# Optimization experiments

Measured on AMD Instinct MI355X. Metric: run time of the kernel, lower is better.

Reference implementation:

```python
import math
import jax, jax.numpy as jnp
from jax import lax
import numpy as np


D_MODEL = 1024
BATCH = 8
SEQ = 4096
DEPTH = 2

GRID_W = 64
CTX_LEN = 256
N_MIXERS = 4
GROUP_WIDTH = D_MODEL // N_MIXERS
MIX_WIDTH = N_MIXERS * GROUP_WIDTH
Q_BLOCK = 128
CHUNK = 128
ROPE_THETA = 10000.0
NORM_EPS = 1e-6
FFN_RES = 0.5
D_FF = ((8 * D_MODEL // 3 + 127) // 128) * 128
N_MOD = 9

A_HEADS = 4
A_V_DIM = GROUP_WIDTH // A_HEADS
A_QK_DIM = A_V_DIM // 2
B_HEADS = 4
B_KV_HEADS = 2
B_HEAD_DIM = GROUP_WIDTH // B_HEADS
C_GROUPS = 4
C_GROUP_DIM = GROUP_WIDTH // C_GROUPS
D_HEADS = 4
D_V_DIM = GROUP_WIDTH // D_HEADS
D_NOPE_DIM = D_V_DIM
D_ROPE_DIM = D_V_DIM // 2
D_Q_RANK = D_MODEL // 4
D_KV_RANK = D_MODEL // 8

IN_SIZES = (A_HEADS * 2 * A_QK_DIM, A_HEADS * 2 * A_QK_DIM, A_HEADS * A_V_DIM,
            B_HEADS * B_HEAD_DIM, B_KV_HEADS * B_HEAD_DIM, B_KV_HEADS * B_HEAD_DIM,
            GROUP_WIDTH, GROUP_WIDTH,
            D_Q_RANK, D_KV_RANK, D_ROPE_DIM)
IN_WIDTH = (2 * A_HEADS * 2 * A_QK_DIM + A_HEADS * A_V_DIM + B_HEADS * B_HEAD_DIM
            + 2 * B_KV_HEADS * B_HEAD_DIM + 2 * GROUP_WIDTH + D_Q_RANK + D_KV_RANK + D_ROPE_DIM)


def rms_norm(x, g):
    xf = x.astype(jnp.float32)
    y = xf * lax.rsqrt(jnp.mean(xf * xf, axis=-1, keepdims=True) + NORM_EPS)
    return (y * g.astype(jnp.float32)).astype(x.dtype)


def layer_norm(x, g, b):
    xf = x.astype(jnp.float32)
    mu = jnp.mean(xf, axis=-1, keepdims=True)
    xc = xf - mu
    y = xc * lax.rsqrt(jnp.mean(xc * xc, axis=-1, keepdims=True) + NORM_EPS)
    return (y * g.astype(jnp.float32) + b.astype(jnp.float32)).astype(x.dtype)


def split_cols(p, sizes):
    idx = [int(i) for i in np.cumsum(sizes)[:-1]]
    return jnp.split(p, idx, axis=-1)


def swiglu(h, w1, w2):
    g, u = jnp.split(h @ w1, 2, axis=-1)
    return (jax.nn.silu(g) * u) @ w2


def lambda_init(layer_idx):
    return 0.8 - 0.6 * math.exp(-0.3 * layer_idx)


def axial_rope_tables(n_rows, rot_dim):
    rows = jnp.repeat(jnp.arange(n_rows, dtype=jnp.float32), GRID_W)
    cols = jnp.tile(jnp.arange(GRID_W, dtype=jnp.float32), n_rows)
    axis_dim = rot_dim // 2
    inv_freq = ROPE_THETA ** (-jnp.arange(0, axis_dim, 2, dtype=jnp.float32) / axis_dim)
    ang_r = rows[:, None] * inv_freq[None, :]
    ang_c = cols[:, None] * inv_freq[None, :]
    return (jnp.cos(ang_r), jnp.sin(ang_r), jnp.cos(ang_c), jnp.sin(ang_c))


def apply_rope_axis(x, cos, sin):
    half = x.shape[-1] // 2
    shp = (1, x.shape[1]) + (1,) * (x.ndim - 3) + (half,)
    cos = cos.reshape(shp)
    sin = sin.reshape(shp)
    xf = x.astype(jnp.float32)
    x1, x2 = xf[..., :half], xf[..., half:]
    return jnp.concatenate([x1 * cos - x2 * sin, x2 * cos + x1 * sin], axis=-1).astype(x.dtype)


def apply_rope_2d(x, tabs):
    cr, sr, cc, sc = tabs
    a = x.shape[-1] // 2
    return jnp.concatenate([apply_rope_axis(x[..., :a], cr, sr),
                            apply_rope_axis(x[..., a:], cc, sc)], axis=-1)


def sweep_query_blocks(fn, q):
    b, s = q.shape[:2]
    nb = s // Q_BLOCK
    qb = jnp.moveaxis(q.reshape((b, nb, Q_BLOCK) + q.shape[2:]), 1, 0)
    out = jnp.moveaxis(lax.map(fn, qb), 0, 1)
    return out.reshape((b, s) + out.shape[3:])


def diff_core(q, k, v, lam, scale):
    s = jnp.einsum('bqhmd,bkhmd->bhmqk', q, k).astype(jnp.float32) * scale
    p = jax.nn.softmax(s, axis=-1)
    w = p[:, :, 0] - lam * p[:, :, 1]
    return jnp.einsum('bhqk,bkhd->bqhd', w.astype(v.dtype), v)


def gqa_core(q, k, v, scale):
    s = jnp.einsum('bqhgd,bkhd->bhgqk', q, k).astype(jnp.float32) * scale
    p = jax.nn.softmax(s, axis=-1).astype(v.dtype)
    return jnp.einsum('bhgqk,bkhd->bqhgd', p, v)


def diff_attention_group(pc, pl, lam_vecs, g_subln, lam_init, rope, need_ctx):
    def heads(q, k, v):
        b, s = q.shape[:2]
        return (q.reshape(b, s, A_HEADS, 2, A_QK_DIM), k.reshape(b, s, A_HEADS, 2, A_QK_DIM),
                v.reshape(b, s, A_HEADS, A_V_DIM))
    qc, kc, vc = heads(*pc)
    ql, kl, vl = heads(*pl)
    ql = apply_rope_2d(ql, rope)
    kl = apply_rope_2d(kl, rope)
    lv = lam_vecs.astype(jnp.float32)
    lam = jnp.exp(jnp.sum(lv[0] * lv[1])) - jnp.exp(jnp.sum(lv[2] * lv[3])) + lam_init
    scale = A_QK_DIM ** -0.5
    k_all = jnp.concatenate([kc, kl], axis=1)
    v_all = jnp.concatenate([vc, vl], axis=1)
    o_lat = sweep_query_blocks(lambda qb: diff_core(qb, k_all, v_all, lam, scale), ql)

    def finish(o):
        b, s = o.shape[:2]
        return (rms_norm(o, g_subln) * (1.0 - lam_init)).reshape(b, s, A_HEADS * A_V_DIM)
    o_ctx = finish(diff_core(qc, kc, vc, lam, scale)) if need_ctx else None
    return o_ctx, finish(o_lat)


def gqa_group(pc, pl, g_qn, g_kn, rope, need_ctx):
    def heads(q, k, v):
        b, s = q.shape[:2]
        q = rms_norm(q.reshape(b, s, B_HEADS, B_HEAD_DIM), g_qn)
        k = rms_norm(k.reshape(b, s, B_KV_HEADS, B_HEAD_DIM), g_kn)
        return q, k, v.reshape(b, s, B_KV_HEADS, B_HEAD_DIM)
    qc, kc, vc = heads(*pc)
    ql, kl, vl = heads(*pl)
    ql = apply_rope_2d(ql, rope)
    kl = apply_rope_2d(kl, rope)
    n_rep = B_HEADS // B_KV_HEADS

    def group(q):
        return q.reshape(q.shape[:2] + (B_KV_HEADS, n_rep, B_HEAD_DIM))

    def flat(o):
        return o.reshape(o.shape[:2] + (B_HEADS * B_HEAD_DIM,))
    scale = B_HEAD_DIM ** -0.5
    k_all = jnp.concatenate([kc, kl], axis=1)
    v_all = jnp.concatenate([vc, vl], axis=1)
    o_lat = sweep_query_blocks(lambda qb: gqa_core(qb, k_all, v_all, scale), group(ql))
    o_ctx = flat(gqa_core(group(qc), kc, vc, scale)) if need_ctx else None
    return o_ctx, flat(o_lat)


def chunk_gmlp(u, v, w_sp, b_sp, ln_g, ln_b):
    u = jax.nn.gelu(u)
    v = layer_norm(jax.nn.gelu(v), ln_g, ln_b)
    b, s, _ = v.shape
    vr = v.reshape(b, s // CHUNK, CHUNK, C_GROUPS, C_GROUP_DIM)
    mixed = jnp.einsum('gpq,bnqgc->bnpgc', w_sp, vr) + b_sp.T[None, None, :, :, None]
    return u * mixed.reshape(b, s, C_GROUPS * C_GROUP_DIM)


def mla_group(pc, pl, g_qa, w_uq, g_kva, w_ukv, rope, need_ctx):
    def expand(cq, ckv, kr):
        b, s = cq.shape[:2]
        q = (rms_norm(cq, g_qa) @ w_uq).reshape(b, s, D_HEADS, D_NOPE_DIM + D_ROPE_DIM)
        kv = (rms_norm(ckv, g_kva) @ w_ukv).reshape(b, s, D_HEADS, D_NOPE_DIM + D_V_DIM)
        return (q[..., :D_NOPE_DIM], q[..., D_NOPE_DIM:], kv[..., :D_NOPE_DIM],
                kv[..., D_NOPE_DIM:], kr[:, :, None, :])

    def assemble(qn, qr, kn, kr):
        q = jnp.concatenate([qn, qr], axis=-1)[:, :, :, None, :]
        k = jnp.concatenate([kn, jnp.broadcast_to(kr, kn.shape[:3] + (D_ROPE_DIM,))], axis=-1)
        return q, k
    qn_c, qr_c, kn_c, v_c, kr_c = expand(*pc)
    qn_l, qr_l, kn_l, v_l, kr_l = expand(*pl)
    qr_l = apply_rope_2d(qr_l, rope)
    kr_l = apply_rope_2d(kr_l, rope)
    q_c, k_c = assemble(qn_c, qr_c, kn_c, kr_c)
    q_l, k_l = assemble(qn_l, qr_l, kn_l, kr_l)
    scale = (D_NOPE_DIM + D_ROPE_DIM) ** -0.5

    def flat(o):
        return o.reshape(o.shape[:2] + (D_HEADS * D_V_DIM,))
    k_all = jnp.concatenate([k_c, k_l], axis=1)
    v_all = jnp.concatenate([v_c, v_l], axis=1)
    o_lat = sweep_query_blocks(lambda qb: gqa_core(qb, k_all, v_all, scale), q_l)
    o_ctx = flat(gqa_core(q_c, k_c, v_c, scale)) if need_ctx else None
    return o_ctx, flat(o_lat)


def trunk_layer(x_ctx, x_lat, mod_ctx, mod_lat, params, ropes, lam_init, need_ctx):
    (g_pre, g_post, w_ffn1_in, w_ffn1_out, w_ffn2_in, w_ffn2_out, w_in, w_out,
     lam_vecs, g_subln, g_qnorm, g_knorm, w_spatial, b_spatial, ln_g, ln_b,
     g_q_a, w_uq, g_kv_a, w_ukv) = params
    rope_a, rope_b, rope_d = ropes

    def mod(m, i):
        return m[:, i, None, :]

    def pre(xs, m, j):
        return rms_norm(xs, g_pre[j]) * (1.0 + mod(m, 3 * j + 1)) + mod(m, 3 * j)

    def post(xs, y, m, j, w):
        return xs + w * mod(m, 3 * j + 2) * rms_norm(y, g_post[j])

    x_ctx = post(x_ctx, swiglu(pre(x_ctx, mod_ctx, 0), w_ffn1_in, w_ffn1_out), mod_ctx, 0, FFN_RES)
    x_lat = post(x_lat, swiglu(pre(x_lat, mod_lat, 0), w_ffn1_in, w_ffn1_out), mod_lat, 0, FFN_RES)

    pc = split_cols(pre(x_ctx, mod_ctx, 1) @ w_in, IN_SIZES)
    pl = split_cols(pre(x_lat, mod_lat, 1) @ w_in, IN_SIZES)
    a_c, a_l = diff_attention_group(pc[0:3], pl[0:3], lam_vecs, g_subln, lam_init, rope_a, need_ctx)
    b_c, b_l = gqa_group(pc[3:6], pl[3:6], g_qnorm, g_knorm, rope_b, need_ctx)
    c_l = chunk_gmlp(pl[6], pl[7], w_spatial, b_spatial, ln_g, ln_b)
    d_c, d_l = mla_group(pc[8:11], pl[8:11], g_q_a, w_uq, g_kv_a, w_ukv, rope_d, need_ctx)
    y_lat = jnp.concatenate([a_l, b_l, c_l, d_l], axis=-1) @ w_out
    x_lat = post(x_lat, y_lat, mod_lat, 1, 1.0)

    x_lat = post(x_lat, swiglu(pre(x_lat, mod_lat, 2), w_ffn2_in, w_ffn2_out), mod_lat, 2, FFN_RES)

    if need_ctx:
        c_c = chunk_gmlp(pc[6], pc[7], w_spatial, b_spatial, ln_g, ln_b)
        y_ctx = jnp.concatenate([a_c, b_c, c_c, d_c], axis=-1) @ w_out
        x_ctx = post(x_ctx, y_ctx, mod_ctx, 1, 1.0)
        x_ctx = post(x_ctx, swiglu(pre(x_ctx, mod_ctx, 2), w_ffn2_in, w_ffn2_out), mod_ctx, 2, FFN_RES)
    return x_ctx, x_lat


def setup_inputs(seed: int = 0) -> dict:
    key = jax.random.key(seed)
    ks = jax.random.split(key, 26)
    f32 = jnp.float32
    L = DEPTH

    def nrm(k, shape, s):
        return jax.random.normal(k, shape, f32) * s

    def gain(k, shape):
        return 1.0 + 0.05 * jax.random.normal(k, shape, f32)
    return {
        'x': nrm(ks[0], (BATCH, SEQ, D_MODEL), 1.0),
        'c': nrm(ks[1], (BATCH, D_MODEL), 1.0),
        'ctx': nrm(ks[2], (BATCH, CTX_LEN, D_MODEL), 1.0),
        'c_ctx': nrm(ks[3], (D_MODEL,), 1.0),
        'w_ada': nrm(ks[4], (L, D_MODEL, N_MOD * D_MODEL), D_MODEL ** -0.5),
        'b_ada': nrm(ks[5], (L, N_MOD * D_MODEL), 0.02),
        'g_pre': gain(ks[6], (L, 3, D_MODEL)),
        'g_post': gain(ks[7], (L, 3, D_MODEL)),
        'w_ffn1_in': nrm(ks[8], (L, D_MODEL, 2 * D_FF), D_MODEL ** -0.5),
        'w_ffn1_out': nrm(ks[9], (L, D_FF, D_MODEL), D_FF ** -0.5),
        'w_ffn2_in': nrm(ks[10], (L, D_MODEL, 2 * D_FF), D_MODEL ** -0.5),
        'w_ffn2_out': nrm(ks[11], (L, D_FF, D_MODEL), D_FF ** -0.5),
        'w_in': nrm(ks[12], (L, D_MODEL, IN_WIDTH), D_MODEL ** -0.5),
        'w_out': nrm(ks[13], (L, MIX_WIDTH, D_MODEL), MIX_WIDTH ** -0.5),
        'lam_vecs': nrm(ks[14], (L, 4, A_QK_DIM), 0.1),
        'g_subln': gain(ks[15], (L, A_V_DIM)),
        'g_qnorm': gain(ks[16], (L, B_HEAD_DIM)),
        'g_knorm': gain(ks[17], (L, B_HEAD_DIM)),
        'w_spatial': nrm(ks[18], (L, C_GROUPS, CHUNK, CHUNK), CHUNK ** -0.5),
        'b_spatial': gain(ks[19], (L, C_GROUPS, CHUNK)),
        'ln_g': gain(ks[20], (L, GROUP_WIDTH)),
        'ln_b': nrm(ks[21], (L, GROUP_WIDTH), 0.02),
        'g_q_a': gain(ks[22], (L, D_Q_RANK)),
        'w_uq': nrm(ks[23], (L, D_Q_RANK, D_HEADS * (D_NOPE_DIM + D_ROPE_DIM)), D_Q_RANK ** -0.5),
        'g_kv_a': gain(ks[24], (L, D_KV_RANK)),
        'w_ukv': nrm(ks[25], (L, D_KV_RANK, D_HEADS * (D_NOPE_DIM + D_V_DIM)), D_KV_RANK ** -0.5),
    }


def reference(x, c, ctx, c_ctx, w_ada, b_ada, g_pre, g_post, w_ffn1_in, w_ffn1_out,
              w_ffn2_in, w_ffn2_out, w_in, w_out, lam_vecs, g_subln, g_qnorm, g_knorm,
              w_spatial, b_spatial, ln_g, ln_b, g_q_a, w_uq, g_kv_a, w_ukv):
    n_rows = x.shape[1] // GRID_W
    ropes = (axial_rope_tables(n_rows, A_QK_DIM),
             axial_rope_tables(n_rows, B_HEAD_DIM),
             axial_rope_tables(n_rows, D_ROPE_DIM))
    x_ctx, x_lat = ctx, x
    for l in range(DEPTH):
        mod_lat = (jax.nn.silu(c) @ w_ada[l] + b_ada[l]).reshape(c.shape[0], N_MOD, D_MODEL)
        mod_ctx = (jax.nn.silu(c_ctx)[None, :] @ w_ada[l] + b_ada[l]).reshape(1, N_MOD, D_MODEL)
        params = (g_pre[l], g_post[l], w_ffn1_in[l], w_ffn1_out[l], w_ffn2_in[l], w_ffn2_out[l],
                  w_in[l], w_out[l], lam_vecs[l], g_subln[l], g_qnorm[l], g_knorm[l],
                  w_spatial[l], b_spatial[l], ln_g[l], ln_b[l],
                  g_q_a[l], w_uq[l], g_kv_a[l], w_ukv[l])
        x_ctx, x_lat = trunk_layer(x_ctx, x_lat, mod_ctx, mod_lat, params, ropes,
                                   lambda_init(l), l < DEPTH - 1)
    return x_lat
```

## Files before the change

### kernel.hip

```cpp
#include <hip/hip_runtime.h>
#include <hip/hip_cooperative_groups.h>
#include <stdint.h>
#include <cstdio>
namespace cg = cooperative_groups;

#ifndef MULTI_LAUNCH
#define MULTI_LAUNCH 0
#endif

typedef unsigned short bf16_t;
using bf16x8 = __attribute__((ext_vector_type(8))) short;
using f32x16 = __attribute__((ext_vector_type(16))) float;
using u32x4 = __attribute__((ext_vector_type(4))) unsigned;
using u32x2 = __attribute__((ext_vector_type(2))) unsigned;

#define DI __device__ __forceinline__
#define MFMA32(a, b, c) __builtin_amdgcn_mfma_f32_32x32x16_bf16((a), (b), (c), 0, 0, 0)

constexpr int NT = 4352;
constexpr int NB = 8;
constexpr int MROWS = NB * NT;
constexpr int DM = 1024;
constexpr int DFF = 2816;
constexpr int NIN = 2304;
constexpr int NTHREADS = 512;
constexpr float EPS = 1e-6f;
constexpr float LOG2E = 1.4426950408889634f;

constexpr size_t OFF_W1 = 0;
constexpr size_t OFF_W2 = 5767168;
constexpr size_t OFF_W3 = 8650752;
constexpr size_t OFF_W4 = 14417920;
constexpr size_t OFF_WIN = 17301504;
constexpr size_t OFF_WOUT = 19660800;
constexpr size_t OFF_WUQ = 20709376;
constexpr size_t OFF_WUKV = 20840448;
constexpr size_t OFF_WSP = 20905984;
constexpr size_t LAYER_W = 20971520;

constexpr size_t QA_OFF = 0;
constexpr size_t KA_OFF = 8912896;
constexpr size_t VAT_OFF = 17825792;
constexpr size_t QB_OFF = 26738688;
constexpr size_t KB_OFF = 35651584;
constexpr size_t VBT_OFF = 40108032;
constexpr size_t QD_OFF = 44564480;
constexpr size_t KD_OFF = 57933824;
constexpr size_t VDT_OFF = 71303168;

struct Params {
  const float *x, *c, *ctx, *c_ctx, *w_ada, *b_ada, *g_pre, *g_post, *w_ffn1_in, *w_ffn1_out, *w_ffn2_in,
      *w_ffn2_out, *w_in, *w_out, *lam_vecs, *g_subln, *g_qnorm, *g_knorm, *w_spatial, *b_spatial, *ln_g, *ln_b,
      *g_q_a, *w_uq, *g_kv_a, *w_ukv;
  float* out;
  bf16_t* wts;
  float* mods;
  float* rope;
  float* xctx;
  bf16_t* h;
  bf16_t* r1;
  bf16_t* r2;
  unsigned* bar;
  int phase_lo, phase_hi;
};

DI int otid() { int t = threadIdx.x; asm volatile("" : "+v"(t)); return t; }
DI float bf2f(bf16_t v) { return __uint_as_float(((unsigned)v) << 16); }
DI bf16_t f2bf(float f) { __bf16 b = (__bf16)f; return __builtin_bit_cast(unsigned short, b); }
DI unsigned pack2(float a, float b) {
  unsigned r;
  asm("v_cvt_pk_bf16_f32 %0, %1, %2" : "=v"(r) : "v"(a), "v"(b));
  return r;
}
DI float max3f(float a, float b, float c) {
  float r;
  asm("v_max3_f32 %0, %1, %2, %3" : "=v"(r) : "v"(a), "v"(b), "v"(c));
  return r;
}
DI int crow(int e, int hh) { return (e & 3) + 8 * (e >> 2) + 4 * hh; }
DI float wave_sum(float v) {
#pragma unroll
  for (int o = 32; o >= 1; o >>= 1) v += __shfl_xor(v, o);
  return v;
}
DI float gelu_tanh(float x) {
  float u = 0.7978845608028654f * (x + 0.044715f * x * x * x);
  return 0.5f * x * (1.f + tanhf(u));
}
DI float silu(float x) { return x / (1.f + __expf(-x)); }

DI void convert_tile(const float* __restrict__ src, int K, int N, int mode, bf16_t* __restrict__ dst, int kt, int nt,
                     float* tile) {
  const int tid = otid();
  {
    const int kl = tid >> 4, n4 = (tid & 15) * 4;
    const int np = nt * 64 + n4;
    int sc = np;
    if (mode == 1) {
      int j = (np >> 7) & 1, tl = np >> 8, cc = np & 127;
      sc = j * DFF + tl * 128 + cc;
    }
    const bool valid = (mode == 1) || (np < N);
#pragma unroll
    for (int half = 0; half < 2; ++half) {
      int k = kl + 32 * half;
      float4 v = make_float4(0.f, 0.f, 0.f, 0.f);
      if (valid) v = *(const float4*)(src + (size_t)(kt * 64 + k) * N + sc);
      float* tp = tile + k * 65 + n4;
      tp[0] = v.x; tp[1] = v.y; tp[2] = v.z; tp[3] = v.w;
    }
  }
  __syncthreads();
  {
    const int nl = tid >> 3, kc = (tid & 7) * 8;
    u32x4 o;
#pragma unroll
    for (int j = 0; j < 4; ++j) o[j] = pack2(tile[(kc + 2 * j) * 65 + nl], tile[(kc + 2 * j + 1) * 65 + nl]);
    *(u32x4*)(dst + (size_t)(nt * 64 + nl) * K + kt * 64 + kc) = o;
  }
  __syncthreads();
}

DI void phase_setup(const Params& p, char* smem, int bid, int nblk) {
  const int tid = otid();
  constexpr int PER_LAYER = 5120;
  constexpr int N_CONV = 2 * PER_LAYER;
  constexpr int N_MOD = 288;
  const int total = N_CONV + N_MOD + 1;
  for (int it = bid; it < total; it += nblk) {
    if (it < N_CONV) {
      const int l = it / PER_LAYER;
      int i = it - l * PER_LAYER;
      bf16_t* wl = p.wts + (size_t)l * LAYER_W;
      float* tile = (float*)smem;
      if (i < 1408) { convert_tile(p.w_ffn1_in + (size_t)l * DM * 2 * DFF, DM, 2 * DFF, 1, wl + OFF_W1, i / 88, i % 88, tile); continue; }
      i -= 1408;
      if (i < 704) { convert_tile(p.w_ffn1_out + (size_t)l * DFF * DM, DFF, DM, 0, wl + OFF_W2, i / 16, i % 16, tile); continue; }
      i -= 704;
      if (i < 1408) { convert_tile(p.w_ffn2_in + (size_t)l * DM * 2 * DFF, DM, 2 * DFF, 1, wl + OFF_W3, i / 88, i % 88, tile); continue; }
      i -= 1408;
      if (i < 704) { convert_tile(p.w_ffn2_out + (size_t)l * DFF * DM, DFF, DM, 0, wl + OFF_W4, i / 16, i % 16, tile); continue; }
      i -= 704;
      if (i < 576) { convert_tile(p.w_in + (size_t)l * DM * 2208, DM, 2208, 0, wl + OFF_WIN, i / 36, i % 36, tile); continue; }
      i -= 576;
      if (i < 256) { convert_tile(p.w_out + (size_t)l * DM * DM, DM, DM, 0, wl + OFF_WOUT, i / 16, i % 16, tile); continue; }
      i -= 256;
      if (i < 32) { convert_tile(p.w_uq + (size_t)l * 256 * 384, 256, 384, 0, wl + OFF_WUQ, i / 8, i % 8, tile); continue; }
      i -= 32;
      if (i < 16) { convert_tile(p.w_ukv + (size_t)l * 128 * 512, 128, 512, 0, wl + OFF_WUKV, i / 8, i % 8, tile); continue; }
      i -= 16;
      {
        const float* s = p.w_spatial + (size_t)l * 65536 + (size_t)i * 4096;
        bf16_t* d = wl + OFF_WSP + (size_t)i * 4096;
        for (int e = tid; e < 4096; e += NTHREADS) d[e] = f2bf(s[e]);
      }
    } else if (it < N_CONV + N_MOD) {
      const int m = it - N_CONV;
      const int l = m / 144, cg64 = m % 144;
      float* s = (float*)smem;
      float* red = (float*)(smem + 36864);
      for (int e = tid; e < 9 * 1024; e += NTHREADS) {
        int b = e >> 10, k = e & 1023;
        float v = (b < 8) ? p.c[b * 1024 + k] : p.c_ctx[k];
        s[e] = silu(v);
      }
      __syncthreads();
      const int w = tid >> 6, lane = tid & 63;
      const int col = cg64 * 64 + lane;
      float acc[9];
#pragma unroll
      for (int b = 0; b < 9; ++b) acc[b] = 0.f;
      const float* wp = p.w_ada + (size_t)l * 1024 * 9216 + col;
      for (int k = w * 128; k < w * 128 + 128; ++k) {
        float wv = wp[(size_t)k * 9216];
#pragma unroll
        for (int b = 0; b < 9; ++b) acc[b] += s[b * 1024 + k] * wv;
      }
#pragma unroll
      for (int b = 0; b < 9; ++b) red[(w * 9 + b) * 64 + lane] = acc[b];
      __syncthreads();
      for (int e = tid; e < 9 * 64; e += NTHREADS) {
        int b = e >> 6, ln = e & 63;
        float t = 0.f;
#pragma unroll
        for (int ww = 0; ww < 8; ++ww) t += red[(ww * 9 + b) * 64 + ln];
        int cc = cg64 * 64 + ln;
        p.mods[((size_t)l * 9 + b) * 9216 + cc] = t + p.b_ada[(size_t)l * 9216 + cc];
      }
      __syncthreads();
    } else {
      for (int e = tid; e < 64 * 8; e += NTHREADS) {
        int pos = e >> 3, j = e & 7;
        float inv = powf(10000.f, -(float)(2 * j) / 16.f);
        float ang = (float)pos * inv;
        p.rope[e] = cosf(ang);
        p.rope[512 + e] = sinf(ang);
      }
      for (int e = tid; e < 64 * 16; e += NTHREADS) {
        int pos = e >> 4, j = e & 15;
        float inv = powf(10000.f, -(float)(2 * j) / 32.f);
        float ang = (float)pos * inv;
        p.rope[1024 + e] = cosf(ang);
        p.rope[2048 + e] = sinf(ang);
      }
    }
  }
}

DI void phase_rowpass(const Params& p, int bid, int nblk, int l_post, int j_post, float wres, int l_pre,
                              int j_pre, bool src_inputs, bool lat_only) {
  const int tid = otid(); const int lane = tid & 63, w = tid >> 6;
  const int gw = bid * 8 + w, nw = nblk * 8;
  const int nrows = lat_only ? NB * 4096 : MROWS;
  const bf16_t* y = p.r2;
  for (int ri = gw; ri < nrows; ri += nw) {
    int R = lat_only ? ((ri >> 12) * NT + 256 + (ri & 4095)) : ri;
    const int b = R / NT, t = R - b * NT;
    const bool isctx = t < 256;
    const int mrow = isctx ? 8 : b;
    const float* src;
    float* dst;
    if (isctx) {
      size_t o = ((size_t)b * 256 + t) * DM;
      src = src_inputs ? p.ctx + o : p.xctx + o;
      dst = p.xctx + o;
    } else {
      size_t o = ((size_t)b * 4096 + (t - 256)) * DM;
      src = src_inputs ? p.x + o : p.out + o;
      dst = p.out + o;
    }
    float xv[16];
#pragma unroll
    for (int c = 0; c < 4; ++c) {
      float4 v = *(const float4*)(src + c * 256 + lane * 4);
      xv[c * 4 + 0] = v.x; xv[c * 4 + 1] = v.y; xv[c * 4 + 2] = v.z; xv[c * 4 + 3] = v.w;
    }
    if (j_post >= 0) {
      float yv[16];
      float ss = 0.f;
#pragma unroll
      for (int c = 0; c < 4; ++c) {
        u32x2 u = *(const u32x2*)(y + (size_t)R * DM + c * 256 + lane * 4);
        yv[c * 4 + 0] = __uint_as_float(u[0] << 16);
        yv[c * 4 + 1] = __uint_as_float(u[0] & 0xffff0000u);
        yv[c * 4 + 2] = __uint_as_float(u[1] << 16);
        yv[c * 4 + 3] = __uint_as_float(u[1] & 0xffff0000u);
#pragma unroll
        for (int q = 0; q < 4; ++q) ss += yv[c * 4 + q] * yv[c * 4 + q];
      }
      ss = wave_sum(ss);
      const float rstd = rsqrtf(ss * (1.f / DM) + EPS) * wres;
      const float* gate = p.mods + ((size_t)l_post * 9 + mrow) * 9216 + (3 * j_post + 2) * DM;
      const float* gp = p.g_post + ((size_t)l_post * 3 + j_post) * DM;
#pragma unroll
      for (int c = 0; c < 4; ++c) {
        float4 g = *(const float4*)(gate + c * 256 + lane * 4);
        float4 gg = *(const float4*)(gp + c * 256 + lane * 4);
        xv[c * 4 + 0] += g.x * yv[c * 4 + 0] * rstd * gg.x;
        xv[c * 4 + 1] += g.y * yv[c * 4 + 1] * rstd * gg.y;
        xv[c * 4 + 2] += g.z * yv[c * 4 + 2] * rstd * gg.z;
        xv[c * 4 + 3] += g.w * yv[c * 4 + 3] * rstd * gg.w;
        *(float4*)(dst + c * 256 + lane * 4) = make_float4(xv[c * 4 + 0], xv[c * 4 + 1], xv[c * 4 + 2], xv[c * 4 + 3]);
      }
    }
    if (j_pre >= 0) {
      float ss = 0.f;
#pragma unroll
      for (int q = 0; q < 16; ++q) ss += xv[q] * xv[q];
      ss = wave_sum(ss);
      const float rstd = rsqrtf(ss * (1.f / DM) + EPS);
      const float* mb = p.mods + ((size_t)l_pre * 9 + mrow) * 9216;
      const float* shift = mb + (3 * j_pre) * DM;
      const float* scale = mb + (3 * j_pre + 1) * DM;
      const float* gp = p.g_pre + ((size_t)l_pre * 3 + j_pre) * DM;
#pragma unroll
      for (int c = 0; c < 4; ++c) {
        float4 sh = *(const float4*)(shift + c * 256 + lane * 4);
        float4 sc = *(const float4*)(scale + c * 256 + lane * 4);
        float4 gg = *(const float4*)(gp + c * 256 + lane * 4);
        float h0 = xv[c * 4 + 0] * rstd * gg.x * (1.f + sc.x) + sh.x;
        float h1 = xv[c * 4 + 1] * rstd * gg.y * (1.f + sc.y) + sh.y;
        float h2 = xv[c * 4 + 2] * rstd * gg.z * (1.f + sc.z) + sh.z;
        float h3 = xv[c * 4 + 3] * rstd * gg.w * (1.f + sc.w) + sh.w;
        u32x2 o;
        o[0] = pack2(h0, h1);
        o[1] = pack2(h2, h3);
        *(u32x2*)(p.h + (size_t)R * DM + c * 256 + lane * 4) = o;
      }
    }
  }
}

enum { EPI_SWIGLU = 0, EPI_Y = 1, EPI_WIN = 2, EPI_UQ = 3, EPI_UKV = 4 };

DI void gemm_mainloop(const bf16_t* __restrict__ A, int lda, const bf16_t* __restrict__ Bt, int ldb, int K, char* smem,
                      f32x16 (&acc)[4][2]) {
  const int tid = otid(), lane = tid & 63, w = tid >> 6, wm = w >> 2, wn = w & 3, r = lane & 31, hh = lane >> 5;
  const int lc = tid & 7, lr = tid >> 3;
  const bf16_t* ap = A + (size_t)lr * lda + lc * 8;
  const bf16_t* bp = Bt + (size_t)lr * ldb + lc * 8;
  const int st_off = lr * 128 + ((lc ^ ((lr >> 1) & 7)) << 4);
  u32x4 ra[4], rb[4];
#pragma unroll
  for (int i = 0; i < 4; ++i)
#pragma unroll
    for (int j = 0; j < 2; ++j)
#pragma unroll
      for (int e = 0; e < 16; ++e) acc[i][j][e] = 0.f;
  const int nk = K >> 6;
#pragma unroll
  for (int i = 0; i < 4; ++i) {
    ra[i] = *(const u32x4*)(ap + (size_t)i * 64 * lda);
    rb[i] = *(const u32x4*)(bp + (size_t)i * 64 * ldb);
  }
#pragma unroll
  for (int i = 0; i < 4; ++i) {
    *(u32x4*)(smem + st_off + i * 8192) = ra[i];
    *(u32x4*)(smem + 32768 + st_off + i * 8192) = rb[i];
  }
  __syncthreads();
  const int sw = (r >> 1) & 7;
#pragma unroll 1
  for (int kt = 0; kt < nk; ++kt) {
    char* cur = smem + (kt & 1) * 65536;
    const bool more = (kt + 1 < nk);
    if (more) {
      ap += 64;
      bp += 64;
#pragma unroll
      for (int i = 0; i < 4; ++i) {
        ra[i] = *(const u32x4*)(ap + (size_t)i * 64 * lda);
        rb[i] = *(const u32x4*)(bp + (size_t)i * 64 * ldb);
      }
    }
    const char* abase = cur + (wm * 128 + r) * 128;
    const char* bbase = cur + 32768 + (wn * 64 + r) * 128;
#pragma unroll
    for (int ks = 0; ks < 4; ++ks) {
      const int off = (((2 * ks + hh) ^ sw) << 4);
      bf16x8 af[4], bfr[2];
#pragma unroll
      for (int i = 0; i < 4; ++i) af[i] = *(const bf16x8*)(abase + i * 4096 + off);
#pragma unroll
      for (int j = 0; j < 2; ++j) bfr[j] = *(const bf16x8*)(bbase + j * 4096 + off);
#pragma unroll
      for (int i = 0; i < 4; ++i)
#pragma unroll
        for (int j = 0; j < 2; ++j) acc[i][j] = MFMA32(af[i], bfr[j], acc[i][j]);
    }
    if (more) {
      char* nxt = smem + ((kt + 1) & 1) * 65536;
#pragma unroll
      for (int i = 0; i < 4; ++i) {
        *(u32x4*)(nxt + st_off + i * 8192) = ra[i];
        *(u32x4*)(nxt + 32768 + st_off + i * 8192) = rb[i];
      }
    }
    __syncthreads();
  }
}

DI int lat_tile(int i) { return (i >> 4) * 17 + 1 + (i & 15); }

DI void gemm_tile(const Params& p, char* smem, int mode, int layer, const bf16_t* A, int lda, const bf16_t* Bt,
                          int K, int rt, int ct) {
  f32x16 acc[4][2];
  const int row0 = rt * 256, col0 = ct * 256;
  gemm_mainloop(A + (size_t)row0 * lda, lda, Bt + (size_t)col0 * K, K, K, smem, acc);
  const int tid = otid(), lane = tid & 63, w = tid >> 6, wm = w >> 2, wn = w & 3, r = lane & 31, hh = lane >> 5;
  const int rb = row0 + wm * 128, cb = col0 + wn * 64;
  const int b = row0 / NT;
  const int tb = rb - b * NT;
  if (mode == EPI_SWIGLU) {
    bf16_t* act = p.r1;
    const int oc = ct * 128 + wn * 32 + r;
#pragma unroll
    for (int i = 0; i < 4; ++i)
#pragma unroll
      for (int e = 0; e < 16; ++e) {
        float g = acc[i][0][e], u = acc[i][1][e];
        act[(size_t)(rb + i * 32 + crow(e, hh)) * DFF + oc] = f2bf(silu(g) * u);
      }
  } else if (mode == EPI_Y) {
    bf16_t* y = p.r2;
#pragma unroll
    for (int i = 0; i < 4; ++i)
#pragma unroll
      for (int j = 0; j < 2; ++j)
#pragma unroll
        for (int e = 0; e < 16; ++e)
          y[(size_t)(rb + i * 32 + crow(e, hh)) * DM + cb + j * 32 + r] = f2bf(acc[i][j][e]);
  } else if (mode == EPI_WIN) {
    const bool isAv = (cb >= 512 && cb < 768);
    const bool isBv = (cb >= 1152 && cb < 1280);
    if (isAv || isBv) {
      bf16_t* vt;
      if (isAv) vt = p.r2 + VAT_OFF + (size_t)((b * 4 + (cb - 512) / 64) * 64) * NT;
      else vt = p.r2 + VBT_OFF + (size_t)((b * 2 + (cb - 1152) / 64) * 64) * NT;
#pragma unroll
      for (int i = 0; i < 4; ++i)
#pragma unroll
        for (int j = 0; j < 2; ++j)
#pragma unroll
          for (int e4 = 0; e4 < 4; ++e4) {
            u32x2 o;
            o[0] = pack2(acc[i][j][e4 * 4 + 0], acc[i][j][e4 * 4 + 1]);
            o[1] = pack2(acc[i][j][e4 * 4 + 2], acc[i][j][e4 * 4 + 3]);
            int t = tb + i * 32 + 8 * e4 + 4 * hh;
            *(u32x2*)(vt + (size_t)(j * 32 + r) * NT + t) = o;
          }
    } else {
      bf16_t* pp = p.r1;
#pragma unroll
      for (int i = 0; i < 4; ++i)
#pragma unroll
        for (int j = 0; j < 2; ++j)
#pragma unroll
          for (int e = 0; e < 16; ++e)
            pp[(size_t)(rb + i * 32 + crow(e, hh)) * NIN + cb + j * 32 + r] = f2bf(acc[i][j][e]);
    }
  } else if (mode == EPI_UQ) {
    const float scale = 0.10206207261596577f * LOG2E;
    const bool isctx = tb < 256;
#pragma unroll
    for (int j = 0; j < 2; ++j) {
      const int n0 = cb + j * 32;
      if (n0 >= 384) continue;
      const int head = n0 / 96, seg = (n0 % 96) / 32;
      bf16_t* qd = p.r2 + QD_OFF + (size_t)(b * 4 + head) * NT * 96 + seg * 32 + r;
#pragma unroll
      for (int i = 0; i < 4; ++i)
#pragma unroll
        for (int e = 0; e < 16; ++e) {
          float v = acc[i][j][e];
          const int t = tb + i * 32 + crow(e, hh);
          if (seg == 2) {
            float pr = __shfl_xor(v, 8);
            if (!isctx) {
              const int pos = t - 256;
              const int pa = (r & 16) ? (pos & 63) : (pos >> 6);
              const float cs = p.rope[pa * 8 + (r & 7)], sn = p.rope[512 + pa * 8 + (r & 7)];
              v = v * cs + ((r & 8) ? pr : -pr) * sn;
            }
          }
          qd[(size_t)t * 96] = f2bf(v * scale);
        }
    }
  } else {
#pragma unroll
    for (int j = 0; j < 2; ++j) {
      const int n0 = cb + j * 32;
      const int head = n0 >> 7, wseg = n0 & 127;
      if (wseg < 64) {
        bf16_t* kd = p.r2 + KD_OFF + (size_t)(b * 4 + head) * NT * 96 + wseg + r;
#pragma unroll
        for (int i = 0; i < 4; ++i)
#pragma unroll
          for (int e = 0; e < 16; ++e) kd[(size_t)(tb + i * 32 + crow(e, hh)) * 96] = f2bf(acc[i][j][e]);
      } else {
        bf16_t* vt = p.r2 + VDT_OFF + (size_t)((b * 4 + head) * 64 + (wseg - 64) + r) * NT;
#pragma unroll
        for (int i = 0; i < 4; ++i)
#pragma unroll
          for (int e4 = 0; e4 < 4; ++e4) {
            u32x2 o;
            o[0] = pack2(acc[i][j][e4 * 4 + 0], acc[i][j][e4 * 4 + 1]);
            o[1] = pack2(acc[i][j][e4 * 4 + 2], acc[i][j][e4 * 4 + 3]);
            *(u32x2*)(vt + tb + i * 32 + 16 * (e4 >> 1) + 8 * hh + 4 * (e4 & 1)) = o;
          }
      }
    }
  }
}


using f32x4 = __attribute__((ext_vector_type(4))) float;
typedef __attribute__((address_space(3))) unsigned lds_u32;
DI int lds_byte8(int r, int c) {
  int st = (r >> 4) * 2 + (c >> 5), rr = r & 15, cc = c & 31, ob = rr * 64 + cc * 2;
  return st * 1024 + (ob ^ (((ob >> 9) & 1) << 5));
}
DI void stage_rc8(int b, int& R, int& C) {
  int st = b / 1024, sb = b % 1024, swz = sb ^ (((sb >> 9) & 1) << 5);
  R = (st >> 1) * 16 + swz / 64;
  C = (st & 1) * 32 + (swz % 64) / 2;
}
#define G8_HT 16384
#define G8_SA(b, h) (smem + ((b) * 2 + (h)) * G8_HT)
#define G8_SB(b, h) (smem + (4 + (b) * 2 + (h)) * G8_HT)
#define G8_STAGE(P, BASE, goff0, goff1, ld, br, kt)                                                              \
  do {                                                                                                            \
    const bf16_t* _g = (BASE) + (size_t)(br) * (ld) + (size_t)(kt) * 64;                                          \
    __builtin_amdgcn_global_load_lds((const unsigned*)(_g + goff0), (lds_u32*)((P) + tid * 16), 16, 0, 0);        \
    __builtin_amdgcn_global_load_lds((const unsigned*)(_g + goff1), (lds_u32*)((P) + tid * 16 + 8192), 16, 0, 0); \
  } while (0)
#define G8_LDA(dst, b, h)                                                                                 \
  _Pragma("unroll") for (int m = 0; m < 4; ++m) _Pragma("unroll") for (int k = 0; k < 2; ++k) dst[m][k] = \
      *(const bf16x8*)(G8_SA(b, h) + lds_byte8(wr * 64 + m * 16 + fr, k * 32 + fq * 8))
#define G8_LDB(dst, b, h)                                                                                 \
  _Pragma("unroll") for (int n = 0; n < 2; ++n) _Pragma("unroll") for (int k = 0; k < 2; ++k) dst[n][k] = \
      *(const bf16x8*)(G8_SB(b, h) + lds_byte8(wc * 32 + n * 16 + fr, k * 32 + fq * 8))
#define G8_MMA(ai, bj, AT, BX)                                                                         \
  do {                                                                                                 \
    __builtin_amdgcn_s_setprio(1);                                                                     \
    _Pragma("unroll") for (int m = 0; m < 4; ++m) _Pragma("unroll") for (int n = 0; n < 2; ++n)        \
        _Pragma("unroll") for (int k = 0; k < 2; ++k) acc[ai][bj][m][n] =                              \
            __builtin_amdgcn_mfma_f32_16x16x32_bf16(AT[m][k], BX[n][k], acc[ai][bj][m][n], 0, 0, 0);   \
    __builtin_amdgcn_s_setprio(0);                                                                     \
  } while (0)
#define G8_WAIT_V(n) asm volatile("s_waitcnt vmcnt(" #n ")" ::: "memory")
#define G8_WAIT_L(n) asm volatile("s_waitcnt lgkmcnt(" #n ")" ::: "memory")
#define G8_BAR __builtin_amdgcn_s_barrier()
#define G8_SCHED __builtin_amdgcn_sched_barrier(0)

DI void gemm8_mainloop(const bf16_t* __restrict__ A, int lda, const bf16_t* __restrict__ Bt, int ldb, int K,
                       __attribute__((address_space(3))) char* smem, f32x4 (&acc)[2][2][4][2]) {
  const int tid = otid();
  const int wid = tid >> 6, lane = tid & 63, wr = wid >> 2, wc = wid & 3, fr = lane & 15, fq = lane >> 4;
  int r0, c0, r1, c1;
  stage_rc8(tid * 16, r0, c0);
  stage_rc8(tid * 16 + 8192, r1, c1);
  const int ga0 = r0 * lda + c0, ga1 = r1 * lda + c1, gb0 = r0 * ldb + c0, gb1 = r1 * ldb + c1;
#pragma unroll
  for (int a = 0; a < 2; ++a)
#pragma unroll
    for (int b = 0; b < 2; ++b)
#pragma unroll
      for (int m = 0; m < 4; ++m)
#pragma unroll
        for (int n = 0; n < 2; ++n) acc[a][b][m][n] = (f32x4){0.f, 0.f, 0.f, 0.f};
  bf16x8 At[4][2], B0[2][2], B1[2][2];
  const int nt = K >> 6;
  G8_WAIT_V(0);
  G8_STAGE(G8_SB(0, 0), Bt, gb0, gb1, ldb, 0, 0);
  G8_STAGE(G8_SA(0, 0), A, ga0, ga1, lda, 0, 0);
  G8_STAGE(G8_SB(0, 1), Bt, gb0, gb1, ldb, 128, 0);
  G8_STAGE(G8_SA(0, 1), A, ga0, ga1, lda, 128, 0);
  if (wr == 1) G8_BAR;
  G8_WAIT_V(4); G8_BAR;
  G8_STAGE(G8_SB(1, 0), Bt, gb0, gb1, ldb, 0, 1);
  G8_STAGE(G8_SA(1, 0), A, ga0, ga1, lda, 0, 1);
  G8_STAGE(G8_SB(1, 1), Bt, gb0, gb1, ldb, 128, 1);
  G8_WAIT_V(6); G8_BAR;
#pragma unroll 1
  for (int t = 0; t < nt - 2; t += 2) {
    G8_LDB(B0, 0, 0); G8_SCHED; G8_LDA(At, 0, 0); G8_STAGE(G8_SA(1, 1), A, ga0, ga1, lda, 128, t + 1);
    G8_WAIT_L(8); G8_BAR; G8_WAIT_L(0); G8_MMA(0, 0, At, B0); G8_BAR; G8_SCHED;
    G8_LDB(B1, 0, 1); G8_STAGE(G8_SB(0, 0), Bt, gb0, gb1, ldb, 0, t + 2);
    G8_BAR; G8_WAIT_L(0); G8_MMA(0, 1, At, B1); G8_BAR;
    G8_LDA(At, 0, 1); G8_STAGE(G8_SA(0, 0), A, ga0, ga1, lda, 0, t + 2);
    G8_BAR; G8_WAIT_L(0); G8_MMA(1, 0, At, B0); G8_BAR; G8_SCHED;
    G8_STAGE(G8_SB(0, 1), Bt, gb0, gb1, ldb, 128, t + 2);
    G8_WAIT_V(6); G8_BAR; G8_MMA(1, 1, At, B1); G8_BAR;
    G8_LDB(B0, 1, 0); G8_SCHED; G8_LDA(At, 1, 0); G8_STAGE(G8_SA(0, 1), A, ga0, ga1, lda, 128, t + 2);
    G8_WAIT_L(8); G8_BAR; G8_WAIT_L(0); G8_MMA(0, 0, At, B0); G8_BAR; G8_SCHED;
    G8_LDB(B1, 1, 1); G8_STAGE(G8_SB(1, 0), Bt, gb0, gb1, ldb, 0, t + 3);
    G8_BAR; G8_WAIT_L(0); G8_MMA(0, 1, At, B1); G8_BAR;
    G8_LDA(At, 1, 1); G8_STAGE(G8_SA(1, 0), A, ga0, ga1, lda, 0, t + 3);
    G8_BAR; G8_WAIT_L(0); G8_MMA(1, 0, At, B0); G8_BAR; G8_SCHED;
    G8_STAGE(G8_SB(1, 1), Bt, gb0, gb1, ldb, 128, t + 3);
    G8_WAIT_V(6); G8_BAR; G8_MMA(1, 1, At, B1); G8_BAR;
  }
  {
    G8_LDB(B0, 0, 0); G8_LDA(At, 0, 0); G8_STAGE(G8_SA(1, 1), A, ga0, ga1, lda, 128, nt - 1);
    G8_BAR; G8_WAIT_L(0); G8_MMA(0, 0, At, B0); G8_BAR;
    G8_LDB(B1, 0, 1); G8_BAR; G8_WAIT_L(0); G8_MMA(0, 1, At, B1); G8_BAR;
    G8_LDA(At, 0, 1); G8_WAIT_V(4); G8_BAR; G8_WAIT_L(0); G8_MMA(1, 0, At, B0); G8_MMA(1, 1, At, B1); G8_BAR;
  }
  {
    G8_LDB(B0, 1, 0); G8_LDA(At, 1, 0); G8_WAIT_V(2); G8_BAR; G8_WAIT_L(0); G8_MMA(0, 0, At, B0); G8_BAR;
    G8_LDB(B1, 1, 1); G8_WAIT_V(0); G8_BAR; G8_WAIT_L(0); G8_MMA(0, 1, At, B1); G8_BAR;
    G8_LDA(At, 1, 1); G8_BAR; G8_WAIT_L(0); G8_MMA(1, 0, At, B0); G8_MMA(1, 1, At, B1); G8_BAR;
  }
  if (wr == 0) G8_BAR;
}

DI void gemm8_tile(const Params& p, char* smem_g, int mode, const bf16_t* A, int lda, const bf16_t* Bt, int K, int rt,
                   int ct) {
  f32x4 acc[2][2][4][2];
  const int row0 = rt * 256, col0 = ct * 256;
  gemm8_mainloop(A + (size_t)row0 * lda, lda, Bt + (size_t)col0 * K, K, K,
                 (__attribute__((address_space(3))) char*)smem_g, acc);
  const int tid = otid();
  const int wid = tid >> 6, lane = tid & 63, wr = wid >> 2, wc = wid & 3, fr = lane & 15, fq = lane >> 4;
  const int b = row0 / NT;
  const int rw = row0 + wr * 64 + fq * 4;
  if (mode == EPI_SWIGLU) {
    bf16_t* act = p.r1;
#pragma unroll
    for (int ai = 0; ai < 2; ++ai)
#pragma unroll
      for (int m = 0; m < 4; ++m)
#pragma unroll
        for (int n = 0; n < 2; ++n)
#pragma unroll
          for (int j = 0; j < 4; ++j) {
            float g = acc[ai][0][m][n][j], u = acc[ai][1][m][n][j];
            act[(size_t)(rw + ai * 128 + m * 16 + j) * DFF + ct * 128 + wc * 32 + n * 16 + fr] = f2bf(silu(g) * u);
          }
  } else if (mode == EPI_Y) {
    bf16_t* y = p.r2;
#pragma unroll
    for (int ai = 0; ai < 2; ++ai)
#pragma unroll
      for (int bj = 0; bj < 2; ++bj)
#pragma unroll
        for (int m = 0; m < 4; ++m)
#pragma unroll
          for (int n = 0; n < 2; ++n)
#pragma unroll
            for (int j = 0; j < 4; ++j)
              y[(size_t)(rw + ai * 128 + m * 16 + j) * DM + col0 + bj * 128 + wc * 32 + n * 16 + fr] =
                  f2bf(acc[ai][bj][m][n][j]);
  } else {
    const int tw16 = row0 - b * NT + wr * 64 + (((fq & 1) << 1) | (fq >> 1)) * 4;
#pragma unroll
    for (int bj = 0; bj < 2; ++bj) {
      const int cb = col0 + bj * 128 + wc * 32;
      const bool isAv = (cb >= 512 && cb < 768);
      const bool isBv = (cb >= 1152 && cb < 1280);
      if (isAv || isBv) {
        bf16_t* vt;
        if (isAv) vt = p.r2 + VAT_OFF + (size_t)((b * 4 + (cb - 512) / 64) * 64 + (cb & 32)) * NT;
        else vt = p.r2 + VBT_OFF + (size_t)((b * 2 + (cb - 1152) / 64) * 64 + (cb & 32)) * NT;
#pragma unroll
        for (int ai = 0; ai < 2; ++ai)
#pragma unroll
          for (int m = 0; m < 4; ++m)
#pragma unroll
            for (int n = 0; n < 2; ++n) {
              u32x2 o;
              o[0] = pack2(acc[ai][bj][m][n][0], acc[ai][bj][m][n][1]);
              o[1] = pack2(acc[ai][bj][m][n][2], acc[ai][bj][m][n][3]);
              *(u32x2*)(vt + (size_t)(n * 16 + fr) * NT + tw16 + ai * 128 + m * 16) = o;
            }
      } else {
        bf16_t* pp = p.r1;
#pragma unroll
        for (int ai = 0; ai < 2; ++ai)
#pragma unroll
          for (int m = 0; m < 4; ++m)
#pragma unroll
            for (int n = 0; n < 2; ++n)
#pragma unroll
              for (int j = 0; j < 4; ++j)
                pp[(size_t)(rw + ai * 128 + m * 16 + j) * NIN + cb + n * 16 + fr] = f2bf(acc[ai][bj][m][n][j]);
      }
    }
  }
}

DI int xcd_vb(int bid, int nblk) {
  if (nblk & 7) return bid;
  return (bid & 7) * (nblk >> 3) + (bid >> 3);
}

DI void phase_gemm(const Params& p, char* smem, int bid, int nblk, int mode, int layer, const bf16_t* A, int lda,
                           const bf16_t* Bt, int K, int nct, bool lat_only) {
  const int nrt = lat_only ? 128 : 136;
  const int total = nrt * nct;
  for (int t = xcd_vb(bid, nblk); t < total; t += nblk) {
    int rti = t / nct, ct = t - rti * nct;
    int rt = lat_only ? lat_tile(rti) : rti;
    gemm8_tile(p, smem, mode, A, lda, Bt, K, rt, ct);
  }
}

DI void phase_rowprep(const Params& p, int bid, int nblk, int l) {
  const int tid = otid(); const int lane = tid & 63, w = tid >> 6;
  const int gw = bid * 8 + w, nw = nblk * 8;
  const float* __restrict__ ropeAc = p.rope;
  const float* __restrict__ ropeAs = p.rope + 512;
  const float* __restrict__ ropeBc = p.rope + 1024;
  const float* __restrict__ ropeBs = p.rope + 2048;
  const float gqn = p.g_qnorm[l * 64 + lane], gkn = p.g_knorm[l * 64 + lane];
  float lng[4], lnb[4], gqa[4], gkva[2];
#pragma unroll
  for (int i = 0; i < 4; ++i) {
    lng[i] = p.ln_g[l * 256 + i * 64 + lane];
    lnb[i] = p.ln_b[l * 256 + i * 64 + lane];
    gqa[i] = p.g_q_a[l * 256 + i * 64 + lane];
  }
  gkva[0] = p.g_kv_a[l * 128 + lane];
  gkva[1] = p.g_kv_a[l * 128 + 64 + lane];
  const float scaleA = 0.17677669529663687f * LOG2E;
  const float scaleB = 0.125f * LOG2E;
  bf16_t* __restrict__ qkv = p.r2;
  for (int R = gw; R < MROWS; R += nw) {
    const int b = R / NT, t = R - b * NT;
    const bool isctx = t < 256;
    const int pos = t - 256;
    const int prow = pos >> 6, pcol = pos & 63;
    bf16_t* P = p.r1 + (size_t)R * NIN;
    float va[8], vb[6], vc[8], vd[6], vkr;
#pragma unroll
    for (int i = 0; i < 8; ++i) va[i] = bf2f(P[i * 64 + lane]);
#pragma unroll
    for (int i = 0; i < 6; ++i) vb[i] = bf2f(P[768 + i * 64 + lane]);
#pragma unroll
    for (int i = 0; i < 8; ++i) vc[i] = bf2f(P[1280 + i * 64 + lane]);
#pragma unroll
    for (int i = 0; i < 6; ++i) vd[i] = bf2f(P[1792 + i * 64 + lane]);
    vkr = bf2f(P[2176 + (lane & 31)]);
    {
      const int d = lane & 31;
      const int pa = (d & 16) ? pcol : prow;
      float cs = 1.f, sn = 0.f;
      if (!isctx) { cs = ropeAc[pa * 8 + (d & 7)]; sn = ropeAs[pa * 8 + (d & 7)]; }
      const float sg = (d & 8) ? sn : -sn;
#pragma unroll
      for (int i = 0; i < 4; ++i) {
        const int hm = (i * 64 + lane) >> 5;
        float vq = va[i], vk = va[4 + i];
        float pq = __shfl_xor(vq, 8), pk = __shfl_xor(vk, 8);
        vq = vq * cs + sg * pq;
        vk = vk * cs + sg * pk;
        size_t o = ((size_t)(b * 8 + hm) * NT + t) * 32 + d;
        qkv[QA_OFF + o] = f2bf(vq * scaleA);
        qkv[KA_OFF + o] = f2bf(vk);
      }
    }
    {
      const int d = lane;
      const int pa = (d & 32) ? pcol : prow;
      float cs = 1.f, sn = 0.f;
      if (!isctx) { cs = ropeBc[pa * 16 + (d & 15)]; sn = ropeBs[pa * 16 + (d & 15)]; }
      const float sg = (d & 16) ? sn : -sn;
      float ss[6];
#pragma unroll
      for (int i = 0; i < 6; ++i) ss[i] = vb[i] * vb[i];
#pragma unroll
      for (int o = 32; o >= 1; o >>= 1)
#pragma unroll
        for (int i = 0; i < 6; ++i) ss[i] += __shfl_xor(ss[i], o);
#pragma unroll
      for (int i = 0; i < 6; ++i) {
        float v = vb[i] * rsqrtf(ss[i] * (1.f / 64.f) + EPS) * (i < 4 ? gqn : gkn);
        float pr = __shfl_xor(v, 16);
        v = v * cs + sg * pr;
        if (i < 4) qkv[QB_OFF + ((size_t)(b * 4 + i) * NT + t) * 64 + d] = f2bf(v * scaleB);
        else qkv[KB_OFF + ((size_t)(b * 2 + (i - 4)) * NT + t) * 64 + d] = f2bf(v);
      }
    }
    {
      float s1 = 0.f, sq = 0.f, skv = 0.f;
#pragma unroll
      for (int i = 0; i < 4; ++i) {
        vc[i] = gelu_tanh(vc[i]);
        vc[4 + i] = gelu_tanh(vc[4 + i]);
        s1 += vc[4 + i];
        sq += vd[i] * vd[i];
      }
      skv = vd[4] * vd[4] + vd[5] * vd[5];
#pragma unroll
      for (int o = 32; o >= 1; o >>= 1) {
        s1 += __shfl_xor(s1, o);
        sq += __shfl_xor(sq, o);
        skv += __shfl_xor(skv, o);
      }
      const float mu = s1 * (1.f / 256.f);
      float s2 = 0.f;
#pragma unroll
      for (int i = 0; i < 4; ++i) { vc[4 + i] -= mu; s2 += vc[4 + i] * vc[4 + i]; }
      s2 = wave_sum(s2);
      const float rln = rsqrtf(s2 * (1.f / 256.f) + EPS);
      const float rq = rsqrtf(sq * (1.f / 256.f) + EPS);
      const float rkv = rsqrtf(skv * (1.f / 128.f) + EPS);
#pragma unroll
      for (int i = 0; i < 4; ++i) {
        P[1280 + i * 64 + lane] = f2bf(vc[i]);
        P[1536 + i * 64 + lane] = f2bf(vc[4 + i] * rln * lng[i] + lnb[i]);
        P[1792 + i * 64 + lane] = f2bf(vd[i] * rq * gqa[i]);
      }
      P[2048 + lane] = f2bf(vd[4] * rkv * gkva[0]);
      P[2048 + 64 + lane] = f2bf(vd[5] * rkv * gkva[1]);
    }
    {
      const int d = lane & 31;
      float kr = vkr;
      float pr = __shfl_xor(kr, 8);
      if (!isctx) {
        const int pa = (d & 16) ? pcol : prow;
        kr = kr * ropeAc[pa * 8 + (d & 7)] + ((d & 8) ? pr : -pr) * ropeAs[pa * 8 + (d & 7)];
      }
      if (lane < 32) {
        const bf16_t kb = f2bf(kr);
#pragma unroll
        for (int hd = 0; hd < 4; ++hd) qkv[KD_OFF + ((size_t)(b * 4 + hd) * NT + t) * 96 + 64 + d] = kb;
      }
    }
  }
}

DI void gmlp_item(const Params& p, char* smem, int l, int ch, int g) {
  const int tid = otid(), lane = tid & 63, w = tid >> 6, r = lane & 31, hh = lane >> 5;
  const int R0 = ch * 128;
  bf16_t* vT = (bf16_t*)smem;
#pragma unroll
  for (int u = 0; u < 2; ++u) {
    const int cid = tid + u * NTHREADS;
    const int q = cid >> 3, cc = cid & 7;
    u32x4 v = *(const u32x4*)(p.r1 + (size_t)(R0 + q) * NIN + 1536 + g * 64 + cc * 8);
#pragma unroll
    for (int j = 0; j < 4; ++j) {
      vT[(cc * 8 + 2 * j) * 136 + q] = (bf16_t)(v[j] & 0xffffu);
      vT[(cc * 8 + 2 * j + 1) * 136 + q] = (bf16_t)(v[j] >> 16);
    }
  }
  __syncthreads();
  const int wp = w >> 1, wc = w & 1;
  const bf16_t* wsp = p.wts + (size_t)l * LAYER_W + OFF_WSP + (size_t)g * 16384;
  f32x16 acc;
#pragma unroll
  for (int e = 0; e < 16; ++e) acc[e] = 0.f;
#pragma unroll
  for (int ks = 0; ks < 8; ++ks) {
    bf16x8 a = *(const bf16x8*)(wsp + (wp * 32 + r) * 128 + ks * 16 + hh * 8);
    bf16x8 bb = *(const bf16x8*)(vT + (wc * 32 + r) * 136 + ks * 16 + hh * 8);
    acc = MFMA32(a, bb, acc);
  }
  const int c = g * 64 + wc * 32 + r;
#pragma unroll
  for (int e = 0; e < 16; ++e) {
    const int pp = wp * 32 + crow(e, hh);
    const float u = bf2f(p.r1[(size_t)(R0 + pp) * NIN + 1280 + c]);
    const float mixed = acc[e] + p.b_spatial[(size_t)l * 512 + g * 128 + pp];
    p.h[(size_t)(R0 + pp) * DM + 512 + c] = f2bf(u * mixed);
  }
  __syncthreads();
}

DI void phase_dexp_gmlp(const Params& p, char* smem, int bid, int nblk, int l) {
  const bool lat_only = (l == 1);
  const bf16_t* wl = p.wts + (size_t)l * LAYER_W;
  const int nch = lat_only ? 256 : 272;
  const int total = 272 + 272 + nch * 4;
  for (int t = xcd_vb(bid, nblk); t < total; t += nblk) {
    if (t < 272) {
      gemm_tile(p, smem, EPI_UQ, l, p.r1 + 1792, NIN, wl + OFF_WUQ, 256, t >> 1, t & 1);
    } else if (t < 544) {
      int u = t - 272;
      gemm_tile(p, smem, EPI_UKV, l, p.r1 + 2048, NIN, wl + OFF_WUKV, 128, u >> 1, u & 1);
    } else {
      int u = t - 544;
      int ci = u >> 2, g = u & 3;
      int ch = lat_only ? ((ci >> 5) * 34 + 2 + (ci & 31)) : ci;
      gmlp_item(p, smem, l, ch, g);
    }
  }
}

template <int CPR>
DI int kswz(int c, int row) {
  if (CPR == 4) return c ^ ((row >> 2) & 3);
  if (CPR == 8) return c ^ ((row >> 1) & 7);
  return (c & 12) | ((c & 3) ^ ((row >> 2) & 3));
}

template <int DQK, int NMAP>
DI void attn_item(const bf16_t* __restrict__ Qb, const bf16_t* __restrict__ Kb, const bf16_t* __restrict__ Vt,
                  int q0, int nkeys, bf16_t* __restrict__ outp, char* smem_g, float lam, float post_scale,
                  const float* __restrict__ g_subln) {
  typedef __attribute__((address_space(3))) char lchar;
  lchar* smem = (lchar*)smem_g;
  constexpr int CPR = DQK / 8;
  constexpr int KMAPB = 64 * CPR * 16;
  constexpr int KBYTES = NMAP * KMAPB;
  constexpr int STAGE = KBYTES + 8192;
  constexpr int NS = 4;
  constexpr int NKS = KBYTES / 16;
  constexpr int GK = (NKS + NTHREADS - 1) / NTHREADS;
  constexpr int KK = DQK / 16;
  constexpr float THR = 6.0f;
  const int tid = otid();
  const int lane = tid & 63, w = tid >> 6, r = lane & 31, hh = lane >> 5;

  asm volatile("s_waitcnt vmcnt(0)" ::: "memory");
  __builtin_amdgcn_s_barrier();
  asm volatile("" ::: "memory");

  bf16x8 qf[NMAP][KK];
  {
    const int qrow = q0 + w * 32 + r;
#pragma unroll
    for (int m = 0; m < NMAP; ++m)
#pragma unroll
      for (int kk = 0; kk < KK; ++kk)
        qf[m][kk] = *(const bf16x8*)(Qb + (size_t)m * NT * DQK + (size_t)qrow * DQK + kk * 16 + hh * 8);
  }
  const bf16_t* ksrc[GK];
  int kslot[GK];
#pragma unroll
  for (int u = 0; u < GK; ++u) {
    int sl = tid + u * NTHREADS;
    if (sl >= NKS) sl = tid;
    const int m = sl / (64 * CPR), rem = sl % (64 * CPR), row = rem / CPR, cp = rem % CPR;
    const int c = kswz<CPR>(cp, row);
    ksrc[u] = Kb + (size_t)m * NT * DQK + (size_t)row * DQK + c * 8;
    kslot[u] = sl * 16;
  }
  const int vrow = tid >> 3, vcp = tid & 7;
  const bf16_t* vsrc = Vt + (size_t)vrow * NT + ((vcp ^ ((vrow >> 1) & 7)) * 8);
  const int vslot = KBYTES + tid * 16;
  const int nt = nkeys >> 6;

#define ATT_ISSUE(tile)                                                                                           \
  do {                                                                                                            \
    const int _tl = (tile) < nt ? (tile) : nt - 1;                                                                \
    lchar* _st = smem + ((tile) & (NS - 1)) * STAGE;                                                              \
    _Pragma("unroll") for (int u = 0; u < GK; ++u) __builtin_amdgcn_global_load_lds(                              \
        (const unsigned*)(ksrc[u] + (size_t)_tl * 64 * DQK), (lds_u32*)(_st + kslot[u]), 16, 0, 0);                \
    __builtin_amdgcn_global_load_lds((const unsigned*)(vsrc + _tl * 64), (lds_u32*)(_st + vslot), 16, 0, 0);      \
  } while (0)

  f32x16 O[NMAP][2];
  float mrun[NMAP], lrun[NMAP];
#pragma unroll
  for (int m = 0; m < NMAP; ++m) {
    mrun[m] = 0.f;
    lrun[m] = 0.f;
#pragma unroll
    for (int d = 0; d < 2; ++d)
#pragma unroll
      for (int e = 0; e < 16; ++e) O[m][d][e] = 0.f;
  }
  ATT_ISSUE(0);
  ATT_ISSUE(1);
  ATT_ISSUE(2);
  const int kq = (r >> 2) & 3, k8 = (r >> 1) & 7;
#pragma unroll 1
  for (int it = 0; it < nt; ++it) {
    if (GK == 1) asm volatile("s_waitcnt vmcnt(4)" ::: "memory");
    else asm volatile("s_waitcnt vmcnt(6)" ::: "memory");
    __builtin_amdgcn_s_barrier();
    asm volatile("" ::: "memory");
    ATT_ISSUE(it + 3);
    const lchar* cur = smem + (it & (NS - 1)) * STAGE;
    bf16x8 pb[NMAP][2][2];
#pragma unroll
    for (int m = 0; m < NMAP; ++m) {
      f32x16 S[2];
      const float ninit = -mrun[m];
#pragma unroll
      for (int t2 = 0; t2 < 2; ++t2) {
#pragma unroll
        for (int e = 0; e < 16; ++e) S[t2][e] = ninit;
#pragma unroll
        for (int kk = 0; kk < KK; ++kk) {
          const int c = kk * 2 + hh;
          const int cp = (CPR == 8) ? (c ^ k8) : ((c & 12) | ((c & 3) ^ kq));
          bf16x8 a = *(const bf16x8*)(cur + m * KMAPB + (t2 * 32 + r) * (CPR * 16) + cp * 16);
          S[t2] = MFMA32(a, qf[m][kk], S[t2]);
        }
      }
      float mx = fmaxf(S[0][0], S[1][0]);
#pragma unroll
      for (int e = 1; e < 16; ++e) mx = max3f(mx, S[0][e], S[1][e]);
      mx = fmaxf(mx, __shfl_xor(mx, 32));
      const bool need = (it == 0) || (mx > THR);
      if (__builtin_amdgcn_ballot_w64(need) != 0ull) {
        const float sh = need ? mx : 0.f;
        const float alpha = (it == 0) ? 1.f : __builtin_amdgcn_exp2f(-sh);
        mrun[m] += sh;
        lrun[m] *= alpha;
#pragma unroll
        for (int d = 0; d < 2; ++d)
#pragma unroll
          for (int e = 0; e < 16; ++e) O[m][d][e] *= alpha;
#pragma unroll
        for (int t2 = 0; t2 < 2; ++t2)
#pragma unroll
          for (int e = 0; e < 16; ++e) S[t2][e] -= sh;
      }
      float sum = 0.f;
#pragma unroll
      for (int t2 = 0; t2 < 2; ++t2)
#pragma unroll
        for (int e = 0; e < 16; ++e) {
          float pv = __builtin_amdgcn_exp2f(S[t2][e]);
          S[t2][e] = pv;
          sum += pv;
        }
      lrun[m] += sum;
#pragma unroll
      for (int t2 = 0; t2 < 2; ++t2)
#pragma unroll
        for (int s2 = 0; s2 < 2; ++s2) {
          u32x4 pk;
#pragma unroll
          for (int j = 0; j < 4; ++j) pk[j] = pack2(S[t2][8 * s2 + 2 * j], S[t2][8 * s2 + 2 * j + 1]);
          pb[m][t2][s2] = __builtin_bit_cast(bf16x8, pk);
        }
    }
    const lchar* vs = cur + KBYTES;
#pragma unroll
    for (int d = 0; d < 2; ++d)
#pragma unroll
      for (int t2 = 0; t2 < 2; ++t2)
#pragma unroll
        for (int s2 = 0; s2 < 2; ++s2) {
          const int c = t2 * 4 + s2 * 2 + hh;
          bf16x8 vf = *(const bf16x8*)(vs + (d * 32 + r) * 128 + ((c ^ k8) * 16));
#pragma unroll
          for (int m = 0; m < NMAP; ++m) O[m][d] = MFMA32(vf, pb[m][t2][s2], O[m][d]);
        }
  }
#undef ATT_ISSUE
  asm volatile("s_waitcnt vmcnt(0)" ::: "memory");
#pragma unroll
  for (int m = 0; m < NMAP; ++m) lrun[m] += __shfl_xor(lrun[m], 32);
  bf16_t* orow = outp + (size_t)(w * 32 + r) * DM;
  if (NMAP == 1) {
    const float inv = 1.f / lrun[0];
#pragma unroll
    for (int d = 0; d < 2; ++d)
#pragma unroll
      for (int e4 = 0; e4 < 4; ++e4) {
        u32x2 o;
        o[0] = pack2(O[0][d][e4 * 4 + 0] * inv, O[0][d][e4 * 4 + 1] * inv);
        o[1] = pack2(O[0][d][e4 * 4 + 2] * inv, O[0][d][e4 * 4 + 3] * inv);
        *(u32x2*)(orow + d * 32 + 8 * e4 + 4 * hh) = o;
      }
  } else {
    const float i1 = 1.f / lrun[0], i2 = lam / lrun[NMAP - 1];
    float ss = 0.f;
#pragma unroll
    for (int d = 0; d < 2; ++d)
#pragma unroll
      for (int e = 0; e < 16; ++e) {
        float o = O[0][d][e] * i1 - O[NMAP - 1][d][e] * i2;
        O[0][d][e] = o;
        ss += o * o;
      }
    ss += __shfl_xor(ss, 32);
    const float rstd = rsqrtf(ss * (1.f / 64.f) + EPS) * post_scale;
#pragma unroll
    for (int d = 0; d < 2; ++d)
#pragma unroll
      for (int e4 = 0; e4 < 4; ++e4) {
        const int dv = d * 32 + 8 * e4 + 4 * hh;
        u32x2 o;
        o[0] = pack2(O[0][d][e4 * 4 + 0] * rstd * g_subln[dv + 0], O[0][d][e4 * 4 + 1] * rstd * g_subln[dv + 1]);
        o[1] = pack2(O[0][d][e4 * 4 + 2] * rstd * g_subln[dv + 2], O[0][d][e4 * 4 + 3] * rstd * g_subln[dv + 3]);
        *(u32x2*)(orow + dv) = o;
      }
  }
}

DI void phase_attn(const Params& p, char* smem, int bid, int nblk, int l) {
  const bool lat_only = (l == 1);
  const int nq = lat_only ? 16 : 17;
  const int per = NB * 4 * nq;
  const int total = 3 * per;
  const float lam_init = (l == 0) ? 0.2f : 0.35550906759096927f;
  float lam;
  {
    const float* lv = p.lam_vecs + l * 128;
    float s1 = 0.f, s2 = 0.f;
    for (int i = 0; i < 32; ++i) { s1 += lv[i] * lv[32 + i]; s2 += lv[64 + i] * lv[96 + i]; }
    lam = expf(s1) - expf(s2) + lam_init;
  }
  for (int t = xcd_vb(bid, nblk); t < total; t += nblk) {
    const int mixer = t / per;
    int u = t - mixer * per;
    const int bh = u / nq;
    int qb = u - bh * nq;
    if (lat_only) qb += 1;
    const int b = bh >> 2, hd = bh & 3;
    const int q0 = qb * 256;
    const int nkeys = (qb == 0) ? 256 : NT;
    bf16_t* mixrow = p.h + ((size_t)b * NT + q0) * DM;
    if (mixer == 0) {
      attn_item<32, 2>(p.r2 + QA_OFF + (size_t)(b * 4 + hd) * 2 * NT * 32, p.r2 + KA_OFF + (size_t)(b * 4 + hd) * 2 * NT * 32,
                       p.r2 + VAT_OFF + (size_t)(b * 4 + hd) * 64 * NT, q0, nkeys, mixrow + hd * 64, smem, lam,
                       1.f - lam_init, p.g_subln + l * 64);
    } else if (mixer == 1) {
      attn_item<96, 1>(p.r2 + QD_OFF + (size_t)(b * 4 + hd) * NT * 96, p.r2 + KD_OFF + (size_t)(b * 4 + hd) * NT * 96,
                       p.r2 + VDT_OFF + (size_t)(b * 4 + hd) * 64 * NT, q0, nkeys, mixrow + 768 + hd * 64, smem, 0.f, 0.f,
                       nullptr);
    } else {
      attn_item<64, 1>(p.r2 + QB_OFF + (size_t)(b * 4 + hd) * NT * 64, p.r2 + KB_OFF + (size_t)(b * 2 + (hd >> 1)) * NT * 64,
                       p.r2 + VBT_OFF + (size_t)(b * 2 + (hd >> 1)) * 64 * NT, q0, nkeys, mixrow + 256 + hd * 64, smem, 0.f,
                       0.f, nullptr);
    }
  }
}


#define XB_TMO      128
#define XB_XCNT(j)  (256  + 64 * (j))
#define XB_XSUB(j)  (1280 + 64 * (j))
#define XB_XGEN(j)  (2304 + 64 * (j))
#define XB_TOP      3328
#define XB_TOPGEN   3392
#define XCD_BAR_WORDS 3456
#define XB_SPIN_CAP (1u << 18)
#define LAS __attribute__((address_space(3)))
DI unsigned xb_ld(unsigned* p) { return __hip_atomic_load(p, __ATOMIC_RELAXED, __HIP_MEMORY_SCOPE_AGENT); }
DI unsigned xb_add(unsigned* p, unsigned v) { return __hip_atomic_fetch_add(p, v, __ATOMIC_RELAXED, __HIP_MEMORY_SCOPE_AGENT); }
DI unsigned xb_xcc_id() { return (unsigned)__builtin_amdgcn_s_getreg((3 << 11) | 20) & 0xFu; }
#define XB_SPIN(cond, bar) do { unsigned _sp = 0; while (cond) { __builtin_amdgcn_s_sleep(1); \
    if ((++_sp & 255u) == 0u) { if (xb_ld(&(bar)[XB_TMO])) break; if (_sp > XB_SPIN_CAP) { atomicAdd(&(bar)[XB_TMO], 1u); break; } } } } while (0)
struct XcdBarrier { unsigned* bar; unsigned x; volatile LAS unsigned* st; };
DI XcdBarrier xcd_barrier_post(unsigned* bar, volatile LAS unsigned* st) {
  XcdBarrier b; b.bar = bar; b.x = xb_xcc_id(); b.st = st;
  if (threadIdx.x == 0) (void)xb_add(&bar[XB_XCNT(b.x)], 1u);
  return b;
}
DI void xcd_barrier_complete(unsigned* bar, unsigned x, unsigned& nloc, unsigned& nx) {
  const unsigned G = gridDim.x * gridDim.y * gridDim.z;
  unsigned sum, cnt, mine, sp = 0u;
  for (;;) {
    sum = 0u; cnt = 0u; mine = 0u;
#pragma unroll
    for (unsigned j = 0; j < 16; ++j) { const unsigned c = xb_ld(&bar[XB_XCNT(j)]); sum += c; cnt += (c > 0u) ? 1u : 0u; mine = (j == x) ? c : mine; }
    if (sum == G) break;
    __builtin_amdgcn_s_sleep(1);
    if ((++sp & 255u) == 0u) { if (xb_ld(&bar[XB_TMO])) break; if (sp > XB_SPIN_CAP) { atomicAdd(&bar[XB_TMO], 1u); break; } }
  }
  nloc = mine > 0u ? mine : 1u; nx = cnt > 0u ? cnt : 1u;
}
DI void xcd_barrier(const XcdBarrier& b) {
  asm volatile("s_waitcnt vmcnt(0)" ::: "memory");
  __syncthreads();
  if (threadIdx.x == 0) {
    unsigned* bar = b.bar;
    __builtin_amdgcn_s_waitcnt(0);
    unsigned nloc = b.st[0], nx = b.st[1];
    if (nloc == 0u) { xcd_barrier_complete(bar, b.x, nloc, nx); b.st[0] = nloc; b.st[1] = nx; }
    const unsigned old = xb_add(&bar[XB_XSUB(b.x)], 1u);
    const unsigned gen = old / nloc;
    if (old + 1u == (gen + 1u) * nloc) {
      __builtin_amdgcn_fence(__ATOMIC_RELEASE, "agent");
      asm volatile("s_waitcnt vmcnt(0)" ::: "memory");
      const unsigned og = xb_add(&bar[XB_TOP], 1u);
      const unsigned tg = og / nx;
      if (og + 1u == (tg + 1u) * nx) xb_add(&bar[XB_TOPGEN], 1u);
      else XB_SPIN(xb_ld(&bar[XB_TOPGEN]) == tg, bar);
      __builtin_amdgcn_fence(__ATOMIC_ACQUIRE, "agent");
      xb_add(&bar[XB_XGEN(b.x)], 1u);
      asm volatile("s_waitcnt vmcnt(0)" ::: "memory");
    } else {
      XB_SPIN(xb_ld(&bar[XB_XGEN(b.x)]) == gen, bar);
      __builtin_amdgcn_fence(__ATOMIC_ACQUIRE, "agent");
      asm volatile("s_waitcnt vmcnt(0)" ::: "memory");
    }
  }
  __syncthreads();
}

#ifndef PROG
#define PROG 0xBA9876543210ull
#define NSTEP 12
#endif
constexpr int N_PHASES = 2 + 2 * NSTEP;
#ifndef PMASK
#define PMASK 0xffff
#endif
#define PM(k) ((PMASK >> (k)) & 1)
#ifndef REPMASK
#define REPMASK 0
#endif

__global__ void __launch_bounds__(NTHREADS) trunk_megakernel(Params p) {
  __shared__ __attribute__((aligned(16))) char smem[131072 + 16];
  cg::grid_group grid = cg::this_grid();
  const int bid = blockIdx.x, nblk = gridDim.x;
  if (threadIdx.x == 0) *(uint4*)(smem + 131072) = make_uint4(0u, 0u, 0u, 0u);
  __syncthreads();
  XcdBarrier xb;
  xb.bar = p.bar; xb.x = 0; xb.st = (volatile LAS unsigned*)(smem + 131072);
  if (p.phase_hi - p.phase_lo > 1) xb = xcd_barrier_post(p.bar, (volatile LAS unsigned*)(smem + 131072));
#pragma unroll 1
  for (int ph = p.phase_lo; ph < p.phase_hi; ++ph) {
    if (ph == 0) {
      if (PM(12)) phase_setup(p, smem, bid, nblk);
    } else if (ph == 1) {
      if (PM(13)) phase_rowpass(p, bid, nblk, 0, -1, 0.f, 0, 0, true, false);
    } else {
      const int l = (ph - 2) / NSTEP, s = (int)((PROG >> (4 * ((ph - 2) % NSTEP))) & 15ull);

      const bf16_t* wl = p.wts + (size_t)l * LAYER_W;
      const bool lo = (l == 1);
      switch (s) {
        case 0: if (PM(0)) phase_gemm(p, smem, bid, nblk, EPI_SWIGLU, l, p.h, DM, wl + OFF_W1, DM, 22, false); break;
        case 1: if (PM(1)) phase_gemm(p, smem, bid, nblk, EPI_Y, l, p.r1, DFF, wl + OFF_W2, DFF, 4, false); break;
        case 2: if (PM(2)) phase_rowpass(p, bid, nblk, l, 0, 0.5f, l, 1, l == 0, false); break;
        case 3: if (PM(3)) phase_gemm(p, smem, bid, nblk, EPI_WIN, l, p.h, DM, wl + OFF_WIN, DM, 9, false); break;
        case 4: if (PM(4)) phase_rowprep(p, bid, nblk, l); break;
        case 5: if (PM(5)) phase_dexp_gmlp(p, smem, bid, nblk, l); break;
        case 6: if (PM(6)) phase_attn(p, smem, bid, nblk, l); break;
        case 7: if (PM(7)) phase_gemm(p, smem, bid, nblk, EPI_Y, l, p.h, DM, wl + OFF_WOUT, DM, 4, lo); break;
        case 8: if (PM(8)) phase_rowpass(p, bid, nblk, l, 1, 1.0f, l, 2, false, lo); break;
        case 9: if (PM(9)) phase_gemm(p, smem, bid, nblk, EPI_SWIGLU, l, p.h, DM, wl + OFF_W3, DM, 22, lo); break;
        case 10: if (PM(10)) phase_gemm(p, smem, bid, nblk, EPI_Y, l, p.r1, DFF, wl + OFF_W4, DFF, 4, lo); break;
        default: if (PM(11)) phase_rowpass(p, bid, nblk, l, 2, 0.5f, l + 1, (l == 0) ? 0 : -1, false, lo); break;
      }
    }
    if (ph + 1 < p.phase_hi) { if (ph == 0) grid.sync(); else xcd_barrier(xb); }
  }
}

extern "C" void kernel_launch(void* const* d_in, const int* in_sizes, int n_in, void* d_out, int out_size, void* d_ws,
                              size_t ws_size, hipStream_t stream) {
  static int grid_blocks = 0;
  if (!grid_blocks) {
    int dev = 0, cus = 0, per_cu = 0;
    hipGetDevice(&dev);
    hipDeviceGetAttribute(&cus, hipDeviceAttributeMultiprocessorCount, dev);
    hipOccupancyMaxActiveBlocksPerMultiprocessor(&per_cu, trunk_megakernel, NTHREADS, 0);
    if (per_cu < 1) per_cu = 1;
    if (per_cu > 1) per_cu = 1;
    grid_blocks = cus * per_cu;
  }
  Params p{};
  const float** pf = (const float**)&p;
  for (int i = 0; i < 26; ++i) pf[i] = (const float*)d_in[i];
  p.out = (float*)d_out;
  char* ws = (char*)d_ws;
  size_t off = 0;
  auto take = [&](size_t bytes) { char* q = ws + off; off += (bytes + 255) & ~(size_t)255; return q; };
  p.wts = (bf16_t*)take(2 * LAYER_W * 2);
  p.mods = (float*)take((size_t)2 * 9 * 9216 * 4);
  p.rope = (float*)take(3072 * 4);
  p.xctx = (float*)take((size_t)2048 * 1024 * 4);
  p.h = (bf16_t*)take((size_t)MROWS * DM * 2);
  p.r1 = (bf16_t*)take((size_t)MROWS * DFF * 2);
  p.r2 = (bf16_t*)take((size_t)MROWS * NIN * 2);
  p.bar = (unsigned*)take(XCD_BAR_WORDS * 4);
  hipMemsetAsync(p.bar, 0, XCD_BAR_WORDS * 4, stream);
  if (off > ws_size) fprintf(stderr, "workspace too small: need %zu have %zu\n", off, ws_size);
#if MULTI_LAUNCH
  for (int ph = 0; ph < N_PHASES; ++ph) {
    Params q = p;
    q.phase_lo = ph;
    q.phase_hi = ph + 1;
    void* args[] = {&q};
    hipError_t e = hipLaunchCooperativeKernel((void*)trunk_megakernel, dim3(grid_blocks), dim3(NTHREADS), args, 0, stream);
    if (e != hipSuccess) fprintf(stderr, "launch failed: %s\n", hipGetErrorString(e));
  }
#else
  p.phase_lo = 0;
  p.phase_hi = N_PHASES;
  void* args[] = {&p};
  hipError_t e = hipLaunchCooperativeKernel((void*)trunk_megakernel, dim3(grid_blocks), dim3(NTHREADS), args, 0, stream);
  if (e != hipSuccess) fprintf(stderr, "cooperative launch failed: %s (grid %d)\n", hipGetErrorString(e), grid_blocks);
#endif
}
```

Before: 5.850 ms.

## Software-pipeline attention, prefetch rowpass rows, widen weight conversion tiles, fast math

Several unrelated changes land together. The attention loop is restructured into a 5-stage ring with explicit stage offsets, and it interleaves the QK of the next map or tile with the PV of the previous one. The row pass now gives each wave a contiguous block of rows, prefetches the next row, and caches the gate, shift, scale and norm vectors in registers. Weight conversion uses 64x256 tiles, and silu, gelu, rope and exp now use hardware exp2, rcp and sin/cos intrinsics. Params are also read through the kernarg pointer. The combined edit adds register pressure and slightly changes numerical precision.

Result: faster. 5.654 ms (-3.3%).

```diff
diff --git a/kernel.hip b/kernel.hip
--- a/kernel.hip
+++ b/kernel.hip
@@ -85,45 +85,52 @@
 }
 DI float gelu_tanh(float x) {
   float u = 0.7978845608028654f * (x + 0.044715f * x * x * x);
-  return 0.5f * x * (1.f + tanhf(u));
-}
-DI float silu(float x) { return x / (1.f + __expf(-x)); }
+  float t = __builtin_amdgcn_exp2f(u * (2.f * LOG2E));
+  float th = 1.f - 2.f * __builtin_amdgcn_rcpf(1.f + t);
+  return 0.5f * x * (1.f + th);
+}
+DI float silu(float x) { return x * __builtin_amdgcn_rcpf(1.f + __builtin_amdgcn_exp2f(-x * LOG2E)); }
 
 DI void convert_tile(const float* __restrict__ src, int K, int N, int mode, bf16_t* __restrict__ dst, int kt, int nt,
                      float* tile) {
   const int tid = otid();
   {
-    const int kl = tid >> 4, n4 = (tid & 15) * 4;
-    const int np = nt * 64 + n4;
+    const int kl = tid >> 6, n4 = (tid & 63) * 4;
+    const int np = nt * 256 + n4;
     int sc = np;
     if (mode == 1) {
       int j = (np >> 7) & 1, tl = np >> 8, cc = np & 127;
       sc = j * DFF + tl * 128 + cc;
     }
     const bool valid = (mode == 1) || (np < N);
-#pragma unroll
-    for (int half = 0; half < 2; ++half) {
-      int k = kl + 32 * half;
-      float4 v = make_float4(0.f, 0.f, 0.f, 0.f);
-      if (valid) v = *(const float4*)(src + (size_t)(kt * 64 + k) * N + sc);
-      float* tp = tile + k * 65 + n4;
-      tp[0] = v.x; tp[1] = v.y; tp[2] = v.z; tp[3] = v.w;
+    float4 v[8];
+#pragma unroll
+    for (int i = 0; i < 8; ++i) {
+      v[i] = make_float4(0.f, 0.f, 0.f, 0.f);
+      if (valid) v[i] = *(const float4*)(src + (size_t)(kt * 64 + kl + 8 * i) * N + sc);
+    }
+#pragma unroll
+    for (int i = 0; i < 8; ++i) {
+      float* tp = tile + (kl + 8 * i) * 257 + n4;
+      tp[0] = v[i].x; tp[1] = v[i].y; tp[2] = v[i].z; tp[3] = v[i].w;
     }
   }
   __syncthreads();
-  {
-    const int nl = tid >> 3, kc = (tid & 7) * 8;
+#pragma unroll
+  for (int i = 0; i < 4; ++i) {
+    const int cid = tid + i * NTHREADS;
+    const int nl = cid >> 3, kc = (cid & 7) * 8;
     u32x4 o;
 #pragma unroll
-    for (int j = 0; j < 4; ++j) o[j] = pack2(tile[(kc + 2 * j) * 65 + nl], tile[(kc + 2 * j + 1) * 65 + nl]);
-    *(u32x4*)(dst + (size_t)(nt * 64 + nl) * K + kt * 64 + kc) = o;
+    for (int j = 0; j < 4; ++j) o[j] = pack2(tile[(kc + 2 * j) * 257 + nl], tile[(kc + 2 * j + 1) * 257 + nl]);
+    *(u32x4*)(dst + (size_t)(nt * 256 + nl) * K + kt * 64 + kc) = o;
   }
   __syncthreads();
 }
 
 DI void phase_setup(const Params& p, char* smem, int bid, int nblk) {
   const int tid = otid();
-  constexpr int PER_LAYER = 5120;
+  constexpr int PER_LAYER = 1292;
   constexpr int N_CONV = 2 * PER_LAYER;
   constexpr int N_MOD = 288;
   const int total = N_CONV + N_MOD + 1;
@@ -133,22 +140,22 @@
       int i = it - l * PER_LAYER;
       bf16_t* wl = p.wts + (size_t)l * LAYER_W;
       float* tile = (float*)smem;
-      if (i < 1408) { convert_tile(p.w_ffn1_in + (size_t)l * DM * 2 * DFF, DM, 2 * DFF, 1, wl + OFF_W1, i / 88, i % 88, tile); continue; }
-      i -= 1408;
-      if (i < 704) { convert_tile(p.w_ffn1_out + (size_t)l * DFF * DM, DFF, DM, 0, wl + OFF_W2, i / 16, i % 16, tile); continue; }
-      i -= 704;
-      if (i < 1408) { convert_tile(p.w_ffn2_in + (size_t)l * DM * 2 * DFF, DM, 2 * DFF, 1, wl + OFF_W3, i / 88, i % 88, tile); continue; }
-      i -= 1408;
-      if (i < 704) { convert_tile(p.w_ffn2_out + (size_t)l * DFF * DM, DFF, DM, 0, wl + OFF_W4, i / 16, i % 16, tile); continue; }
-      i -= 704;
-      if (i < 576) { convert_tile(p.w_in + (size_t)l * DM * 2208, DM, 2208, 0, wl + OFF_WIN, i / 36, i % 36, tile); continue; }
-      i -= 576;
-      if (i < 256) { convert_tile(p.w_out + (size_t)l * DM * DM, DM, DM, 0, wl + OFF_WOUT, i / 16, i % 16, tile); continue; }
-      i -= 256;
-      if (i < 32) { convert_tile(p.w_uq + (size_t)l * 256 * 384, 256, 384, 0, wl + OFF_WUQ, i / 8, i % 8, tile); continue; }
-      i -= 32;
-      if (i < 16) { convert_tile(p.w_ukv + (size_t)l * 128 * 512, 128, 512, 0, wl + OFF_WUKV, i / 8, i % 8, tile); continue; }
-      i -= 16;
+      if (i < 352) { convert_tile(p.w_ffn1_in + (size_t)l * DM * 2 * DFF, DM, 2 * DFF, 1, wl + OFF_W1, i / 22, i % 22, tile); continue; }
+      i -= 352;
+      if (i < 176) { convert_tile(p.w_ffn1_out + (size_t)l * DFF * DM, DFF, DM, 0, wl + OFF_W2, i / 4, i % 4, tile); continue; }
+      i -= 176;
+      if (i < 352) { convert_tile(p.w_ffn2_in + (size_t)l * DM * 2 * DFF, DM, 2 * DFF, 1, wl + OFF_W3, i / 22, i % 22, tile); continue; }
+      i -= 352;
+      if (i < 176) { convert_tile(p.w_ffn2_out + (size_t)l * DFF * DM, DFF, DM, 0, wl + OFF_W4, i / 4, i % 4, tile); continue; }
+      i -= 176;
+      if (i < 144) { convert_tile(p.w_in + (size_t)l * DM * 2208, DM, 2208, 0, wl + OFF_WIN, i / 9, i % 9, tile); continue; }
+      i -= 144;
+      if (i < 64) { convert_tile(p.w_out + (size_t)l * DM * DM, DM, DM, 0, wl + OFF_WOUT, i / 4, i % 4, tile); continue; }
+      i -= 64;
+      if (i < 8) { convert_tile(p.w_uq + (size_t)l * 256 * 384, 256, 384, 0, wl + OFF_WUQ, i / 2, i % 2, tile); continue; }
+      i -= 8;
+      if (i < 4) { convert_tile(p.w_ukv + (size_t)l * 128 * 512, 128, 512, 0, wl + OFF_WUKV, i / 2, i % 2, tile); continue; }
+      i -= 4;
       {
         const float* s = p.w_spatial + (size_t)l * 65536 + (size_t)i * 4096;
         bf16_t* d = wl + OFF_WSP + (size_t)i * 4096;
@@ -191,17 +198,17 @@
     } else {
       for (int e = tid; e < 64 * 8; e += NTHREADS) {
         int pos = e >> 3, j = e & 7;
-        float inv = powf(10000.f, -(float)(2 * j) / 16.f);
-        float ang = (float)pos * inv;
-        p.rope[e] = cosf(ang);
-        p.rope[512 + e] = sinf(ang);
+        float inv = __builtin_amdgcn_exp2f(-(float)j * (13.287712379549449f / 8.f));
+        float rev = (float)pos * inv * 0.15915494309189535f;
+        p.rope[e] = __builtin_amdgcn_cosf(rev);
+        p.rope[512 + e] = __builtin_amdgcn_sinf(rev);
       }
       for (int e = tid; e < 64 * 16; e += NTHREADS) {
         int pos = e >> 4, j = e & 15;
-        float inv = powf(10000.f, -(float)(2 * j) / 32.f);
-        float ang = (float)pos * inv;
-        p.rope[1024 + e] = cosf(ang);
-        p.rope[2048 + e] = sinf(ang);
+        float inv = __builtin_amdgcn_exp2f(-(float)j * (13.287712379549449f / 16.f));
+        float rev = (float)pos * inv * 0.15915494309189535f;
+        p.rope[1024 + e] = __builtin_amdgcn_cosf(rev);
+        p.rope[2048 + e] = __builtin_amdgcn_sinf(rev);
       }
     }
   }
@@ -212,76 +219,101 @@
   const int tid = otid(); const int lane = tid & 63, w = tid >> 6;
   const int gw = bid * 8 + w, nw = nblk * 8;
   const int nrows = lat_only ? NB * 4096 : MROWS;
-  const bf16_t* y = p.r2;
-  for (int ri = gw; ri < nrows; ri += nw) {
-    int R = lat_only ? ((ri >> 12) * NT + 256 + (ri & 4095)) : ri;
-    const int b = R / NT, t = R - b * NT;
+  const int rpw = (nrows + nw - 1) / nw;
+  const int r_begin = gw * rpw, r_end = (r_begin + rpw < nrows) ? r_begin + rpw : nrows;
+  const bf16_t* __restrict__ y = p.r2;
+  const bool has_post = j_post >= 0, has_pre = j_pre >= 0;
+  float4 gate[4], gpo[4], shf[4], scl[4], gpr[4];
+  int cur_mrow = -1;
+  const float* __restrict__ gpost_p = p.g_post + ((size_t)l_post * 3 + (has_post ? j_post : 0)) * DM;
+  const float* __restrict__ gpre_p = p.g_pre + ((size_t)(has_pre ? l_pre : 0) * 3 + (has_pre ? j_pre : 0)) * DM;
+#pragma unroll
+  for (int c = 0; c < 4; ++c) {
+    gpo[c] = has_post ? *(const float4*)(gpost_p + c * 256 + lane * 4) : make_float4(0.f, 0.f, 0.f, 0.f);
+    gpr[c] = has_pre ? *(const float4*)(gpre_p + c * 256 + lane * 4) : make_float4(0.f, 0.f, 0.f, 0.f);
+    gate[c] = shf[c] = scl[c] = make_float4(0.f, 0.f, 0.f, 0.f);
+  }
+  float4 xn[4];
+  u32x2 yn[4];
+#define RP_ROW(ri, R, bb, tt)                                              \
+  const int R = lat_only ? (((ri) >> 12) * NT + 256 + ((ri) & 4095)) : (ri); \
+  const int bb = R / NT, tt = R - bb * NT;
+#define RP_SRC(bb, tt, ptr)                                                                       \
+  const float* ptr;                                                                               \
+  if ((tt) < 256) ptr = (src_inputs ? p.ctx : p.xctx) + ((size_t)(bb) * 256 + (tt)) * DM;        \
+  else ptr = (src_inputs ? p.x : p.out) + ((size_t)(bb) * 4096 + ((tt) - 256)) * DM;
+  if (r_begin < r_end) {
+    RP_ROW(r_begin, R0, b0, t0)
+    RP_SRC(b0, t0, s0)
+#pragma unroll
+    for (int c = 0; c < 4; ++c) {
+      xn[c] = *(const float4*)(s0 + c * 256 + lane * 4);
+      if (has_post) yn[c] = *(const u32x2*)(y + (size_t)R0 * DM + c * 256 + lane * 4);
+    }
+  }
+  for (int ri = r_begin; ri < r_end; ++ri) {
+    RP_ROW(ri, R, b, t)
     const bool isctx = t < 256;
     const int mrow = isctx ? 8 : b;
-    const float* src;
-    float* dst;
-    if (isctx) {
-      size_t o = ((size_t)b * 256 + t) * DM;
-      src = src_inputs ? p.ctx + o : p.xctx + o;
-      dst = p.xctx + o;
-    } else {
-      size_t o = ((size_t)b * 4096 + (t - 256)) * DM;
-      src = src_inputs ? p.x + o : p.out + o;
-      dst = p.out + o;
-    }
-    float xv[16];
+    float* dst = isctx ? p.xctx + ((size_t)b * 256 + t) * DM : p.out + ((size_t)b * 4096 + (t - 256)) * DM;
+    float xv[16], yv[16];
 #pragma unroll
     for (int c = 0; c < 4; ++c) {
-      float4 v = *(const float4*)(src + c * 256 + lane * 4);
-      xv[c * 4 + 0] = v.x; xv[c * 4 + 1] = v.y; xv[c * 4 + 2] = v.z; xv[c * 4 + 3] = v.w;
-    }
-    if (j_post >= 0) {
-      float yv[16];
+      xv[c * 4 + 0] = xn[c].x; xv[c * 4 + 1] = xn[c].y; xv[c * 4 + 2] = xn[c].z; xv[c * 4 + 3] = xn[c].w;
+      yv[c * 4 + 0] = __uint_as_float(yn[c][0] << 16);
+      yv[c * 4 + 1] = __uint_as_float(yn[c][0] & 0xffff0000u);
+      yv[c * 4 + 2] = __uint_as_float(yn[c][1] << 16);
+      yv[c * 4 + 3] = __uint_as_float(yn[c][1] & 0xffff0000u);
+    }
+    if (ri + 1 < r_end) {
+      RP_ROW(ri + 1, Rn, bn, tn)
+      RP_SRC(bn, tn, sn)
+#pragma unroll
+      for (int c = 0; c < 4; ++c) {
+        xn[c] = *(const float4*)(sn + c * 256 + lane * 4);
+        if (has_post) yn[c] = *(const u32x2*)(y + (size_t)Rn * DM + c * 256 + lane * 4);
+      }
+    }
+    if (mrow != cur_mrow) {
+      cur_mrow = mrow;
+      const float* mpo = p.mods + ((size_t)l_post * 9 + mrow) * 9216 + (3 * (has_post ? j_post : 0) + 2) * DM;
+      const float* mpr = p.mods + ((size_t)(has_pre ? l_pre : 0) * 9 + mrow) * 9216 + (3 * (has_pre ? j_pre : 0)) * DM;
+#pragma unroll
+      for (int c = 0; c < 4; ++c) {
+        if (has_post) gate[c] = *(const float4*)(mpo + c * 256 + lane * 4);
+        if (has_pre) {
+          shf[c] = *(const float4*)(mpr + c * 256 + lane * 4);
+          scl[c] = *(const float4*)(mpr + DM + c * 256 + lane * 4);
+        }
+      }
+    }
+    if (has_post) {
       float ss = 0.f;
 #pragma unroll
-      for (int c = 0; c < 4; ++c) {
-        u32x2 u = *(const u32x2*)(y + (size_t)R * DM + c * 256 + lane * 4);
-        yv[c * 4 + 0] = __uint_as_float(u[0] << 16);
-        yv[c * 4 + 1] = __uint_as_float(u[0] & 0xffff0000u);
-        yv[c * 4 + 2] = __uint_as_float(u[1] << 16);
-        yv[c * 4 + 3] = __uint_as_float(u[1] & 0xffff0000u);
-#pragma unroll
-        for (int q = 0; q < 4; ++q) ss += yv[c * 4 + q] * yv[c * 4 + q];
-      }
+      for (int q = 0; q < 16; ++q) ss += yv[q] * yv[q];
       ss = wave_sum(ss);
       const float rstd = rsqrtf(ss * (1.f / DM) + EPS) * wres;
-      const float* gate = p.mods + ((size_t)l_post * 9 + mrow) * 9216 + (3 * j_post + 2) * DM;
-      const float* gp = p.g_post + ((size_t)l_post * 3 + j_post) * DM;
 #pragma unroll
       for (int c = 0; c < 4; ++c) {
-        float4 g = *(const float4*)(gate + c * 256 + lane * 4);
-        float4 gg = *(const float4*)(gp + c * 256 + lane * 4);
-        xv[c * 4 + 0] += g.x * yv[c * 4 + 0] * rstd * gg.x;
-        xv[c * 4 + 1] += g.y * yv[c * 4 + 1] * rstd * gg.y;
-        xv[c * 4 + 2] += g.z * yv[c * 4 + 2] * rstd * gg.z;
-        xv[c * 4 + 3] += g.w * yv[c * 4 + 3] * rstd * gg.w;
+        xv[c * 4 + 0] += gate[c].x * yv[c * 4 + 0] * rstd * gpo[c].x;
+        xv[c * 4 + 1] += gate[c].y * yv[c * 4 + 1] * rstd * gpo[c].y;
+        xv[c * 4 + 2] += gate[c].z * yv[c * 4 + 2] * rstd * gpo[c].z;
+        xv[c * 4 + 3] += gate[c].w * yv[c * 4 + 3] * rstd * gpo[c].w;
         *(float4*)(dst + c * 256 + lane * 4) = make_float4(xv[c * 4 + 0], xv[c * 4 + 1], xv[c * 4 + 2], xv[c * 4 + 3]);
       }
     }
-    if (j_pre >= 0) {
+    if (has_pre) {
       float ss = 0.f;
 #pragma unroll
       for (int q = 0; q < 16; ++q) ss += xv[q] * xv[q];
       ss = wave_sum(ss);
       const float rstd = rsqrtf(ss * (1.f / DM) + EPS);
-      const float* mb = p.mods + ((size_t)l_pre * 9 + mrow) * 9216;
-      const float* shift = mb + (3 * j_pre) * DM;
-      const float* scale = mb + (3 * j_pre + 1) * DM;
-      const float* gp = p.g_pre + ((size_t)l_pre * 3 + j_pre) * DM;
 #pragma unroll
       for (int c = 0; c < 4; ++c) {
-        float4 sh = *(const float4*)(shift + c * 256 + lane * 4);
-        float4 sc = *(const float4*)(scale + c * 256 + lane * 4);
-        float4 gg = *(const float4*)(gp + c * 256 + lane * 4);
-        float h0 = xv[c * 4 + 0] * rstd * gg.x * (1.f + sc.x) + sh.x;
-        float h1 = xv[c * 4 + 1] * rstd * gg.y * (1.f + sc.y) + sh.y;
-        float h2 = xv[c * 4 + 2] * rstd * gg.z * (1.f + sc.z) + sh.z;
-        float h3 = xv[c * 4 + 3] * rstd * gg.w * (1.f + sc.w) + sh.w;
+        float h0 = xv[c * 4 + 0] * rstd * gpr[c].x * (1.f + scl[c].x) + shf[c].x;
+        float h1 = xv[c * 4 + 1] * rstd * gpr[c].y * (1.f + scl[c].y) + shf[c].y;
+        float h2 = xv[c * 4 + 2] * rstd * gpr[c].z * (1.f + scl[c].z) + shf[c].z;
+        float h3 = xv[c * 4 + 3] * rstd * gpr[c].w * (1.f + scl[c].w) + shf[c].w;
         u32x2 o;
         o[0] = pack2(h0, h1);
         o[1] = pack2(h2, h3);
@@ -289,6 +321,8 @@
       }
     }
   }
+#undef RP_ROW
+#undef RP_SRC
 }
 
 enum { EPI_SWIGLU = 0, EPI_Y = 1, EPI_WIN = 2, EPI_UQ = 3, EPI_UKV = 4 };
@@ -867,7 +901,7 @@
   constexpr int KMAPB = 64 * CPR * 16;
   constexpr int KBYTES = NMAP * KMAPB;
   constexpr int STAGE = KBYTES + 8192;
-  constexpr int NS = 4;
+  constexpr int NS = 5;
   constexpr int NKS = KBYTES / 16;
   constexpr int GK = (NKS + NTHREADS - 1) / NTHREADS;
   constexpr int KK = DQK / 16;
@@ -904,14 +938,19 @@
   const int vslot = KBYTES + tid * 16;
   const int nt = nkeys >> 6;
 
-#define ATT_ISSUE(tile)                                                                                           \
+#define ATT_ISSUE(tile, stoff)                                                                                    \
   do {                                                                                                            \
     const int _tl = (tile) < nt ? (tile) : nt - 1;                                                                \
-    lchar* _st = smem + ((tile) & (NS - 1)) * STAGE;                                                              \
+    lchar* _st = smem + (stoff);                                                                                  \
     _Pragma("unroll") for (int u = 0; u < GK; ++u) __builtin_amdgcn_global_load_lds(                              \
         (const unsigned*)(ksrc[u] + (size_t)_tl * 64 * DQK), (lds_u32*)(_st + kslot[u]), 16, 0, 0);                \
     __builtin_amdgcn_global_load_lds((const unsigned*)(vsrc + _tl * 64), (lds_u32*)(_st + vslot), 16, 0, 0);      \
   } while (0)
+#define ATT_WAITG()                                                    \
+  do {                                                                 \
+    if (GK == 1) asm volatile("s_waitcnt vmcnt(2)" ::: "memory");      \
+    else asm volatile("s_waitcnt vmcnt(3)" ::: "memory");              \
+  } while (0)
 
   f32x16 O[NMAP][2];
   float mrun[NMAP], lrun[NMAP];
@@ -924,88 +963,138 @@
 #pragma unroll
       for (int e = 0; e < 16; ++e) O[m][d][e] = 0.f;
   }
-  ATT_ISSUE(0);
-  ATT_ISSUE(1);
-  ATT_ISSUE(2);
   const int kq = (r >> 2) & 3, k8 = (r >> 1) & 7;
+  const int koff = r * (CPR * 16), voff = r * 128;
+
+#define ATT_QK(Sx, so, m, base)                                                                          \
+  do {                                                                                                   \
+    _Pragma("unroll") for (int t2 = 0; t2 < 2; ++t2) {                                                   \
+      _Pragma("unroll") for (int e = 0; e < 16; ++e) Sx[t2][e] = -(base);                                \
+      _Pragma("unroll") for (int kk = 0; kk < KK; ++kk) {                                                \
+        const int c = kk * 2 + hh;                                                                       \
+        const int cp = (CPR == 8) ? (c ^ k8) : ((c & 12) | ((c & 3) ^ kq));                              \
+        bf16x8 a = *(const bf16x8*)(smem + (so) + (m) * KMAPB + t2 * 32 * (CPR * 16) + koff + cp * 16);  \
+        Sx[t2] = MFMA32(a, qf[m][kk], Sx[t2]);                                                           \
+      }                                                                                                  \
+    }                                                                                                    \
+  } while (0)
+#define ATT_PV(Px, so, m)                                                                                \
+  do {                                                                                                   \
+    _Pragma("unroll") for (int d = 0; d < 2; ++d) _Pragma("unroll") for (int t2 = 0; t2 < 2; ++t2)       \
+        _Pragma("unroll") for (int s2 = 0; s2 < 2; ++s2) {                                               \
+      const int c = t2 * 4 + s2 * 2 + hh;                                                                \
+      bf16x8 vf = *(const bf16x8*)(smem + (so) + KBYTES + d * 32 * 128 + voff + ((c ^ k8) * 16));        \
+      O[m][d] = MFMA32(vf, Px[t2][s2], O[m][d]);                                                         \
+    }                                                                                                    \
+  } while (0)
+#define ATT_SOFTMAX(Sx, sbase, Px, m, first)                                                             \
+  do {                                                                                                   \
+    float mx = fmaxf(Sx[0][0], Sx[1][0]);                                                                \
+    _Pragma("unroll") for (int e = 1; e < 16; ++e) mx = max3f(mx, Sx[0][e], Sx[1][e]);                   \
+    mx = fmaxf(mx, __shfl_xor(mx, 32));                                                                  \
+    const float drift = mrun[m] - (sbase);                                                               \
+    const float mxr = mx - drift;                                                                        \
+    const bool up = (first) || (mxr > THR);                                                              \
+    if (__builtin_amdgcn_ballot_w64(up || (drift != 0.f)) != 0ull) {                                     \
+      const float sh = up ? mxr : 0.f;                                                                   \
+      const float alpha = (first) ? 1.f : __builtin_amdgcn_exp2f(-sh);                                   \
+      mrun[m] += sh;                                                                                     \
+      lrun[m] *= alpha;                                                                                  \
+      _Pragma("unroll") for (int d = 0; d < 2; ++d) _Pragma("unroll") for (int e = 0; e < 16; ++e)       \
+          O[m][d][e] *= alpha;                                                                           \
+      const float tot = drift + sh;                                                                      \
+      _Pragma("unroll") for (int t2 = 0; t2 < 2; ++t2) _Pragma("unroll") for (int e = 0; e < 16; ++e)    \
+          Sx[t2][e] -= tot;                                                                              \
+    }                                                                                                    \
+    float sum = 0.f;                                                                                     \
+    _Pragma("unroll") for (int t2 = 0; t2 < 2; ++t2) _Pragma("unroll") for (int e = 0; e < 16; ++e) {    \
+      float pv = __builtin_amdgcn_exp2f(Sx[t2][e]);                                                      \
+      Sx[t2][e] = pv;                                                                                    \
+      sum += pv;                                                                                         \
+    }                                                                                                    \
+    lrun[m] += sum;                                                                                      \
+    _Pragma("unroll") for (int t2 = 0; t2 < 2; ++t2) _Pragma("unroll") for (int s2 = 0; s2 < 2; ++s2) {  \
+      u32x4 pk;                                                                                          \
+      _Pragma("unroll") for (int j = 0; j < 4; ++j)                                                      \
+          pk[j] = pack2(Sx[t2][8 * s2 + 2 * j], Sx[t2][8 * s2 + 2 * j + 1]);                             \
+      Px[t2][s2] = __builtin_bit_cast(bf16x8, pk);                                                       \
+    }                                                                                                    \
+  } while (0)
+
+  f32x16 Sa[2], Sb[2];
+  bf16x8 Pa[2][2], Pb[2][2];
+  float basea = 0.f, baseb = 0.f;
+#pragma unroll
+  for (int t2 = 0; t2 < 2; ++t2)
+#pragma unroll
+    for (int s2 = 0; s2 < 2; ++s2) {
+      u32x4 z = {0u, 0u, 0u, 0u};
+      Pa[t2][s2] = __builtin_bit_cast(bf16x8, z);
+      Pb[t2][s2] = __builtin_bit_cast(bf16x8, z);
+    }
+  ATT_ISSUE(0, 0);
+  ATT_ISSUE(1, STAGE);
+  ATT_ISSUE(2, 2 * STAGE);
+  if (GK == 1) asm volatile("s_waitcnt vmcnt(4)" ::: "memory");
+  else asm volatile("s_waitcnt vmcnt(6)" ::: "memory");
+  __builtin_amdgcn_s_barrier();
+  asm volatile("" ::: "memory");
+  ATT_QK(Sa, 0, 0, 0.f);
+  int sp = 0, sc = 0, sn = STAGE, si = 3 * STAGE;
+#define ATT_ADV()                                         \
+  do {                                                    \
+    sp = sc; sc = sn;                                     \
+    sn = (sn + STAGE == NS * STAGE) ? 0 : sn + STAGE;     \
+    si = (si + STAGE == NS * STAGE) ? 0 : si + STAGE;     \
+  } while (0)
+  if (NMAP == 2) {
 #pragma unroll 1
-  for (int it = 0; it < nt; ++it) {
-    if (GK == 1) asm volatile("s_waitcnt vmcnt(4)" ::: "memory");
-    else asm volatile("s_waitcnt vmcnt(6)" ::: "memory");
-    __builtin_amdgcn_s_barrier();
-    asm volatile("" ::: "memory");
-    ATT_ISSUE(it + 3);
-    const lchar* cur = smem + (it & (NS - 1)) * STAGE;
-    bf16x8 pb[NMAP][2][2];
-#pragma unroll
-    for (int m = 0; m < NMAP; ++m) {
-      f32x16 S[2];
-      const float ninit = -mrun[m];
-#pragma unroll
-      for (int t2 = 0; t2 < 2; ++t2) {
-#pragma unroll
-        for (int e = 0; e < 16; ++e) S[t2][e] = ninit;
-#pragma unroll
-        for (int kk = 0; kk < KK; ++kk) {
-          const int c = kk * 2 + hh;
-          const int cp = (CPR == 8) ? (c ^ k8) : ((c & 12) | ((c & 3) ^ kq));
-          bf16x8 a = *(const bf16x8*)(cur + m * KMAPB + (t2 * 32 + r) * (CPR * 16) + cp * 16);
-          S[t2] = MFMA32(a, qf[m][kk], S[t2]);
-        }
-      }
-      float mx = fmaxf(S[0][0], S[1][0]);
-#pragma unroll
-      for (int e = 1; e < 16; ++e) mx = max3f(mx, S[0][e], S[1][e]);
-      mx = fmaxf(mx, __shfl_xor(mx, 32));
-      const bool need = (it == 0) || (mx > THR);
-      if (__builtin_amdgcn_ballot_w64(need) != 0ull) {
-        const float sh = need ? mx : 0.f;
-        const float alpha = (it == 0) ? 1.f : __builtin_amdgcn_exp2f(-sh);
-        mrun[m] += sh;
-        lrun[m] *= alpha;
-#pragma unroll
-        for (int d = 0; d < 2; ++d)
-#pragma unroll
-          for (int e = 0; e < 16; ++e) O[m][d][e] *= alpha;
-#pragma unroll
-        for (int t2 = 0; t2 < 2; ++t2)
-#pragma unroll
-          for (int e = 0; e < 16; ++e) S[t2][e] -= sh;
-      }
-      float sum = 0.f;
-#pragma unroll
-      for (int t2 = 0; t2 < 2; ++t2)
-#pragma unroll
-        for (int e = 0; e < 16; ++e) {
-          float pv = __builtin_amdgcn_exp2f(S[t2][e]);
-          S[t2][e] = pv;
-          sum += pv;
-        }
-      lrun[m] += sum;
-#pragma unroll
-      for (int t2 = 0; t2 < 2; ++t2)
-#pragma unroll
-        for (int s2 = 0; s2 < 2; ++s2) {
-          u32x4 pk;
-#pragma unroll
-          for (int j = 0; j < 4; ++j) pk[j] = pack2(S[t2][8 * s2 + 2 * j], S[t2][8 * s2 + 2 * j + 1]);
-          pb[m][t2][s2] = __builtin_bit_cast(bf16x8, pk);
-        }
-    }
-    const lchar* vs = cur + KBYTES;
-#pragma unroll
-    for (int d = 0; d < 2; ++d)
-#pragma unroll
-      for (int t2 = 0; t2 < 2; ++t2)
-#pragma unroll
-        for (int s2 = 0; s2 < 2; ++s2) {
-          const int c = t2 * 4 + s2 * 2 + hh;
-          bf16x8 vf = *(const bf16x8*)(vs + (d * 32 + r) * 128 + ((c ^ k8) * 16));
-#pragma unroll
-          for (int m = 0; m < NMAP; ++m) O[m][d] = MFMA32(vf, pb[m][t2][s2], O[m][d]);
-        }
+    for (int j = 0; j < nt; ++j) {
+      ATT_WAITG();
+      __builtin_amdgcn_s_barrier();
+      asm volatile("" ::: "memory");
+      ATT_ISSUE(j + 3, si);
+      baseb = mrun[NMAP - 1];
+      ATT_QK(Sb, sc, NMAP - 1, baseb);
+      ATT_PV(Pb, sp, NMAP - 1);
+      ATT_SOFTMAX(Sa, basea, Pa, 0, (j == 0));
+      basea = mrun[0];
+      ATT_QK(Sa, sn, 0, basea);
+      ATT_PV(Pa, sc, 0);
+      ATT_SOFTMAX(Sb, baseb, Pb, NMAP - 1, (j == 0));
+      ATT_ADV();
+    }
+    ATT_PV(Pb, sp, NMAP - 1);
+  } else {
+#pragma unroll 1
+    for (int j = 0; j < nt; j += 2) {
+      ATT_WAITG();
+      __builtin_amdgcn_s_barrier();
+      asm volatile("" ::: "memory");
+      ATT_ISSUE(j + 3, si);
+      baseb = mrun[0];
+      ATT_QK(Sb, sn, 0, baseb);
+      ATT_PV(Pb, sp, 0);
+      ATT_SOFTMAX(Sa, basea, Pa, 0, (j == 0));
+      ATT_ADV();
+      ATT_WAITG();
+      __builtin_amdgcn_s_barrier();
+      asm volatile("" ::: "memory");
+      ATT_ISSUE(j + 4, si);
+      basea = mrun[0];
+      ATT_QK(Sa, sn, 0, basea);
+      ATT_PV(Pa, sp, 0);
+      ATT_SOFTMAX(Sb, baseb, Pb, 0, false);
+      ATT_ADV();
+    }
+    ATT_PV(Pb, sp, 0);
   }
 #undef ATT_ISSUE
+#undef ATT_WAITG
+#undef ATT_QK
+#undef ATT_PV
+#undef ATT_SOFTMAX
+#undef ATT_ADV
   asm volatile("s_waitcnt vmcnt(0)" ::: "memory");
 #pragma unroll
   for (int m = 0; m < NMAP; ++m) lrun[m] += __shfl_xor(lrun[m], 32);
@@ -1058,7 +1147,7 @@
     const float* lv = p.lam_vecs + l * 128;
     float s1 = 0.f, s2 = 0.f;
     for (int i = 0; i < 32; ++i) { s1 += lv[i] * lv[32 + i]; s2 += lv[64 + i] * lv[96 + i]; }
-    lam = expf(s1) - expf(s2) + lam_init;
+    lam = __builtin_amdgcn_exp2f(s1 * LOG2E) - __builtin_amdgcn_exp2f(s2 * LOG2E) + lam_init;
   }
   for (int t = xcd_vb(bid, nblk); t < total; t += nblk) {
     const int mixer = t / per;
@@ -1149,6 +1238,12 @@
   __syncthreads();
 }
 
+DI const Params& kp() {
+  auto k = __builtin_amdgcn_kernarg_segment_ptr();
+  asm volatile("" : "+s"(k));
+  return *(const Params*)k;
+}
+
 #ifndef PROG
 #define PROG 0xBA9876543210ull
 #define NSTEP 12
@@ -1174,27 +1269,27 @@
 #pragma unroll 1
   for (int ph = p.phase_lo; ph < p.phase_hi; ++ph) {
     if (ph == 0) {
-      if (PM(12)) phase_setup(p, smem, bid, nblk);
+      if (PM(12)) phase_setup(kp(), smem, bid, nblk);
     } else if (ph == 1) {
-      if (PM(13)) phase_rowpass(p, bid, nblk, 0, -1, 0.f, 0, 0, true, false);
+      if (PM(13)) phase_rowpass(kp(), bid, nblk, 0, -1, 0.f, 0, 0, true, false);
     } else {
       const int l = (ph - 2) / NSTEP, s = (int)((PROG >> (4 * ((ph - 2) % NSTEP))) & 15ull);
 
-      const bf16_t* wl = p.wts + (size_t)l * LAYER_W;
+
       const bool lo = (l == 1);
       switch (s) {
-        case 0: if (PM(0)) phase_gemm(p, smem, bid, nblk, EPI_SWIGLU, l, p.h, DM, wl + OFF_W1, DM, 22, false); break;
-        case 1: if (PM(1)) phase_gemm(p, smem, bid, nblk, EPI_Y, l, p.r1, DFF, wl + OFF_W2, DFF, 4, false); break;
-        case 2: if (PM(2)) phase_rowpass(p, bid, nblk, l, 0, 0.5f, l, 1, l == 0, false); break;
-        case 3: if (PM(3)) phase_gemm(p, smem, bid, nblk, EPI_WIN, l, p.h, DM, wl + OFF_WIN, DM, 9, false); break;
-        case 4: if (PM(4)) phase_rowprep(p, bid, nblk, l); break;
-        case 5: if (PM(5)) phase_dexp_gmlp(p, smem, bid, nblk, l); break;
-        case 6: if (PM(6)) phase_attn(p, smem, bid, nblk, l); break;
-        case 7: if (PM(7)) phase_gemm(p, smem, bid, nblk, EPI_Y, l, p.h, DM, wl + OFF_WOUT, DM, 4, lo); break;
-        case 8: if (PM(8)) phase_rowpass(p, bid, nblk, l, 1, 1.0f, l, 2, false, lo); break;
-        case 9: if (PM(9)) phase_gemm(p, smem, bid, nblk, EPI_SWIGLU, l, p.h, DM, wl + OFF_W3, DM, 22, lo); break;
-        case 10: if (PM(10)) phase_gemm(p, smem, bid, nblk, EPI_Y, l, p.r1, DFF, wl + OFF_W4, DFF, 4, lo); break;
-        default: if (PM(11)) phase_rowpass(p, bid, nblk, l, 2, 0.5f, l + 1, (l == 0) ? 0 : -1, false, lo); break;
+        case 0: if (PM(0)) phase_gemm(kp(), smem, bid, nblk, EPI_SWIGLU, l, kp().h, DM, kp().wts + (size_t)l * LAYER_W + OFF_W1, DM, 22, false); break;
+        case 1: if (PM(1)) phase_gemm(kp(), smem, bid, nblk, EPI_Y, l, kp().r1, DFF, kp().wts + (size_t)l * LAYER_W + OFF_W2, DFF, 4, false); break;
+        case 2: if (PM(2)) phase_rowpass(kp(), bid, nblk, l, 0, 0.5f, l, 1, l == 0, false); break;
+        case 3: if (PM(3)) phase_gemm(kp(), smem, bid, nblk, EPI_WIN, l, kp().h, DM, kp().wts + (size_t)l * LAYER_W + OFF_WIN, DM, 9, false); break;
+        case 4: if (PM(4)) phase_rowprep(kp(), bid, nblk, l); break;
+        case 5: if (PM(5)) phase_dexp_gmlp(kp(), smem, bid, nblk, l); break;
+        case 6: if (PM(6)) phase_attn(kp(), smem, bid, nblk, l); break;
+        case 7: if (PM(7)) phase_gemm(kp(), smem, bid, nblk, EPI_Y, l, kp().h, DM, kp().wts + (size_t)l * LAYER_W + OFF_WOUT, DM, 4, lo); break;
+        case 8: if (PM(8)) phase_rowpass(kp(), bid, nblk, l, 1, 1.0f, l, 2, false, lo); break;
+        case 9: if (PM(9)) phase_gemm(kp(), smem, bid, nblk, EPI_SWIGLU, l, kp().h, DM, kp().wts + (size_t)l * LAYER_W + OFF_W3, DM, 22, lo); break;
+        case 10: if (PM(10)) phase_gemm(kp(), smem, bid, nblk, EPI_Y, l, kp().r1, DFF, kp().wts + (size_t)l * LAYER_W + OFF_W4, DFF, 4, lo); break;
+        default: if (PM(11)) phase_rowpass(kp(), bid, nblk, l, 2, 0.5f, l + 1, (l == 0) ? 0 : -1, false, lo); break;
       }
     }
     if (ph + 1 < p.phase_hi) { if (ph == 0) grid.sync(); else xcd_barrier(xb); }
```
